# Kernel optimization log

Measured on AMD Instinct MI355X. Metric: run time of the kernel, lower is better.

Reference implementation:

```python
import math
import jax, jax.numpy as jnp
from jax import lax

D_MODEL = 1024
BATCH = 16
SEQ = 2048
DEPTH = 4

HEAD_DIM = 64
ROT_DIM = HEAD_DIM // 4
ROPE_THETA = 500000.0
BLOCK = 128
NORM_EPS = 1e-6

RWKV_HEADS = 6
RWKV_WIDTH = RWKV_HEADS * HEAD_DIM
DECAY_RANK = 64
ICL_RANK = 64
GN_EPS = 64e-5
DECAY_SCALE = math.exp(-0.5)

DSA_HEADS = 4
DSA_WIDTH = DSA_HEADS * HEAD_DIM
IDX_HEADS = 8
IDX_DIM = 32
IDX_ROT_DIM = IDX_DIM // 4
DSA_TOPK = 256

DIL_WINDOWS = (128, 512, 2048)
DIL_RATES = (1, 4, 16)
DIL_GROUPS = 3
DIL_HEADS_PER_GROUP = 2
DIL_HEADS = DIL_GROUPS * DIL_HEADS_PER_GROUP
DIL_WIDTH = DIL_HEADS * HEAD_DIM

MIX_WIDTH = RWKV_WIDTH + DSA_WIDTH + DIL_WIDTH
PLE_DIM = 256

RWKV_COLS = (RWKV_WIDTH, RWKV_WIDTH, RWKV_WIDTH, RWKV_WIDTH, DECAY_RANK, ICL_RANK)
RWKV_IN_WIDTH = 4 * RWKV_WIDTH + DECAY_RANK + ICL_RANK
DSA_COLS = (DSA_WIDTH, HEAD_DIM, HEAD_DIM, IDX_HEADS * IDX_DIM, IDX_DIM, IDX_HEADS, DSA_WIDTH)
DSA_IN_WIDTH = 2 * DSA_WIDTH + 2 * HEAD_DIM + IDX_HEADS * IDX_DIM + IDX_DIM + IDX_HEADS
DIL_COLS = (DIL_WIDTH, DIL_WIDTH, DIL_WIDTH, DIL_WIDTH)
DIL_IN_WIDTH = 4 * DIL_WIDTH
IN_COLS = RWKV_IN_WIDTH + DSA_IN_WIDTH + DIL_IN_WIDTH


def rms_norm(x, g):
    xf = x.astype(jnp.float32)
    y = xf * lax.rsqrt(jnp.mean(xf * xf, axis=-1, keepdims=True) + NORM_EPS)
    return (y * g.astype(jnp.float32)).astype(x.dtype)


def split_cols(z, widths):
    out, off = [], 0
    for w in widths:
        out.append(z[..., off:off + w])
        off += w
    return out


def rope_tables(seq, rot_dim):
    half = rot_dim // 2
    inv = ROPE_THETA ** (-jnp.arange(half, dtype=jnp.float32) / half)
    ang = jnp.arange(seq, dtype=jnp.float32)[:, None] * inv[None, :]
    return jnp.cos(ang), jnp.sin(ang)


def partial_rope(x, cos, sin):
    half = cos.shape[-1]
    c = cos[None, :, None, :].astype(x.dtype)
    s = sin[None, :, None, :].astype(x.dtype)
    x1, x2, rest = x[..., :half], x[..., half:2 * half], x[..., 2 * half:]
    return jnp.concatenate([x1 * c - x2 * s, x2 * c + x1 * s, rest], axis=-1)


def token_shift_mix(z, mu):
    prev = jnp.pad(z, ((0, 0), (1, 0), (0, 0)))[:, :-1]
    return z + (prev - z) * mu


def rwkv7_branch(z, mu, w0, w_up, a0, a_up, k_k, k_a, r_k, ln_g, ln_b):
    B, S, _ = z.shape
    f32 = jnp.float32
    z = token_shift_mix(z, mu)
    r, k, v, g, wd, ad = split_cols(z, RWKV_COLS)
    heads = lambda t: t.astype(f32).reshape(B, S, RWKV_HEADS, HEAD_DIM)
    per_head = lambda t: t.astype(f32).reshape(RWKV_HEADS, HEAD_DIM)
    w = jnp.exp(-DECAY_SCALE * jax.nn.sigmoid((w0 + jnp.tanh(wd) @ w_up).astype(f32)))
    a = jax.nn.sigmoid((a0 + ad @ a_up).astype(f32))
    r, k, v, w, a = heads(r), heads(k), heads(v), heads(w), heads(a)
    kk = k * per_head(k_k)
    kk = kk / jnp.maximum(jnp.linalg.norm(kk, axis=-1, keepdims=True), 1e-12)
    k = k * (1.0 + (a - 1.0) * per_head(k_a))

    def step(state, inp):
        r_t, w_t, k_t, v_t, kk_t, a_t = inp
        sa = jnp.einsum('bhvk,bhk->bhv', state, -kk_t)
        state = (state * w_t[:, :, None, :]
                 + sa[..., None] * (kk_t * a_t)[:, :, None, :]
                 + v_t[..., None] * k_t[:, :, None, :])
        return state, jnp.einsum('bhvk,bhk->bhv', state, r_t)

    seq_first = lambda t: jnp.moveaxis(t, 1, 0)
    s0 = jnp.zeros((B, RWKV_HEADS, HEAD_DIM, HEAD_DIM), f32)
    _, y = lax.scan(step, s0, (seq_first(r), seq_first(w), seq_first(k), seq_first(v), seq_first(kk), seq_first(a)))
    y = jnp.moveaxis(y, 0, 1)
    mean = jnp.mean(y, axis=-1, keepdims=True)
    var = jnp.mean(jnp.square(y - mean), axis=-1, keepdims=True)
    y = ((y - mean) * lax.rsqrt(var + GN_EPS)).reshape(B, S, RWKV_WIDTH) * ln_g.astype(f32) + ln_b.astype(f32)
    bonus = jnp.sum(r * k * r_k.astype(f32), axis=-1, keepdims=True) * v
    y = y + bonus.reshape(B, S, RWKV_WIDTH)
    return (y * jax.nn.silu(g.astype(f32))).astype(z.dtype)


def dsa_branch(z, cos, sin, icos, isin):
    B, S, _ = z.shape
    f32 = jnp.float32
    q, k, v, iq, ik, iw, g = split_cols(z, DSA_COLS)
    q = partial_rope(q.reshape(B, S, DSA_HEADS, HEAD_DIM), cos, sin)
    k = partial_rope(k[:, :, None, :], cos, sin)[:, :, 0]
    iq = partial_rope(iq.reshape(B, S, IDX_HEADS, IDX_DIM), icos, isin)
    ik = partial_rope(ik[:, :, None, :], icos, isin)[:, :, 0]
    iw = iw * (IDX_HEADS ** -0.5)
    topk = min(DSA_TOPK, S // 4)
    nb = S // BLOCK
    key_pos = jnp.arange(S)
    gather = jax.vmap(lambda table, idx: table[idx])

    def block_fn(args):
        qb, iqb, iwb, start = args
        qpos = start + jnp.arange(BLOCK)
        sc = jnp.einsum('bqhd,bsd->bqhs', iqb, ik).astype(f32) * (IDX_DIM ** -0.5)
        sc = jnp.einsum('bqhs,bqh->bqs', jax.nn.relu(sc), iwb.astype(f32))
        sc = jnp.where((key_pos[None, :] <= qpos[:, None])[None], sc, -jnp.inf)
        _, idx = lax.top_k(sc, topk)
        valid = idx <= qpos[None, :, None]
        ks = gather(k, idx)
        vs = gather(v, idx)
        att = jnp.einsum('bqhd,bqkd->bqhk', qb, ks).astype(f32) * (HEAD_DIM ** -0.5)
        att = jnp.where(valid[:, :, None, :], att, -jnp.inf)
        probs = jax.nn.softmax(att, axis=-1).astype(vs.dtype)
        return jnp.einsum('bqhk,bqkd->bqhd', probs, vs)

    blocks = lambda t: jnp.moveaxis(t.reshape(B, nb, BLOCK, *t.shape[2:]), 1, 0)
    out = lax.map(block_fn, (blocks(q), blocks(iq), blocks(iw), jnp.arange(nb) * BLOCK))
    out = jnp.moveaxis(out, 0, 1).reshape(B, S, DSA_WIDTH)
    return out * jax.nn.silu(g)


def banded_attention(q, k, v, max_steps):
    N, n, H, dh = q.shape
    nb = -(-n // BLOCK)
    pad = nb * BLOCK - n
    to_blocks = lambda t: jnp.pad(t, ((0, 0), (0, pad), (0, 0), (0, 0))).reshape(N, nb, BLOCK, H, dh)
    qb, kb, vb = to_blocks(q), to_blocks(k), to_blocks(v)
    prev = lambda t: jnp.concatenate([jnp.zeros_like(t[:, :1]), t[:, :-1]], axis=1)
    kc = jnp.concatenate([prev(kb), kb], axis=2)
    vc = jnp.concatenate([prev(vb), vb], axis=2)
    s = jnp.einsum('nbqhd,nbkhd->nbhqk', qb, kc).astype(jnp.float32) * (HEAD_DIM ** -0.5)
    qi = jnp.arange(BLOCK)[:, None] + BLOCK
    kj = jnp.arange(2 * BLOCK)[None, :]
    dist = qi - kj
    band = (dist >= 0) & (dist <= max_steps)
    has_prev = (jnp.arange(nb)[:, None, None] > 0) | (kj[None] >= BLOCK)
    mask = band[None] & has_prev
    s = jnp.where(mask[None, :, None], s, -jnp.inf)
    m = jnp.max(s, axis=-1, keepdims=True)
    e = jnp.exp(s - m)
    l = jnp.sum(e, axis=-1, keepdims=True)
    o = jnp.einsum('nbhqk,nbkhd->nbqhd', (e / l).astype(v.dtype), vc)
    lse = (m + jnp.log(l))[..., 0]
    o = o.reshape(N, nb * BLOCK, H, dh)[:, :n]
    lse = jnp.moveaxis(lse, 2, 3).reshape(N, nb * BLOCK, H)[:, :n]
    return o, lse


def dilated_group(q, k, v, rate, steps):
    B, S, H, dh = q.shape
    n = S // rate
    to_res = lambda t: jnp.swapaxes(t.reshape(B, n, rate, H, dh), 1, 2).reshape(B * rate, n, H, dh)
    o, lse = banded_attention(to_res(q), to_res(k), to_res(v), steps)
    o = jnp.swapaxes(o.reshape(B, rate, n, H, dh), 1, 2).reshape(B, S, H, dh)
    lse = jnp.swapaxes(lse.reshape(B, rate, n, H), 1, 2).reshape(B, S, H)
    return o, lse


def dilated_branch(z, cos, sin):
    B, S, _ = z.shape
    q, k, v, g = split_cols(z, DIL_COLS)
    heads = lambda t: t.reshape(B, S, DIL_HEADS, HEAD_DIM)
    q = partial_rope(heads(q), cos, sin)
    k = partial_rope(heads(k), cos, sin)
    v = heads(v)
    outs, lses = [], []
    for gi in range(DIL_GROUPS):
        hs = slice(gi * DIL_HEADS_PER_GROUP, (gi + 1) * DIL_HEADS_PER_GROUP)
        o, lse = dilated_group(q[:, :, hs], k[:, :, hs], v[:, :, hs], DIL_RATES[gi], DIL_WINDOWS[gi] // DIL_RATES[gi])
        outs.append(o)
        lses.append(lse)
    o = jnp.stack(outs, axis=2)
    alpha = jax.nn.softmax(jnp.stack(lses, axis=2), axis=2)
    o = (o * alpha[..., None].astype(o.dtype)).reshape(B, S, DIL_WIDTH)
    return o * jax.nn.silu(g)


def setup_inputs(seed: int = 0) -> dict:
    key = jax.random.key(seed)
    ks = jax.random.split(key, 20)
    f32 = jnp.float32
    nrm = lambda kk, shape, scale: scale * jax.random.normal(kk, shape, f32)
    L = DEPTH
    return {
        'x': nrm(ks[0], (BATCH, SEQ, D_MODEL), 1.0),
        'p': nrm(ks[1], (DEPTH, BATCH, SEQ, PLE_DIM), 1.0),
        'norm_g': 1.0 + nrm(ks[2], (L, D_MODEL), 0.05),
        'w_in': nrm(ks[3], (L, D_MODEL, IN_COLS), D_MODEL ** -0.5),
        'tshift_mu': jax.random.uniform(ks[4], (L, RWKV_IN_WIDTH), f32),
        'rwkv_w0': jax.random.uniform(ks[5], (L, RWKV_WIDTH), f32, -6.0, 1.0),
        'rwkv_w_up': nrm(ks[6], (L, DECAY_RANK, RWKV_WIDTH), DECAY_RANK ** -0.5),
        'rwkv_a0': nrm(ks[7], (L, RWKV_WIDTH), 0.5),
        'rwkv_a_up': nrm(ks[8], (L, ICL_RANK, RWKV_WIDTH), ICL_RANK ** -0.5),
        'rwkv_k_k': 0.85 + nrm(ks[9], (L, RWKV_WIDTH), 0.05),
        'rwkv_k_a': 1.0 + nrm(ks[10], (L, RWKV_WIDTH), 0.05),
        'rwkv_r_k': nrm(ks[11], (L, RWKV_HEADS, HEAD_DIM), 0.1),
        'rwkv_ln_g': 1.0 + nrm(ks[12], (L, RWKV_WIDTH), 0.05),
        'rwkv_ln_b': nrm(ks[13], (L, RWKV_WIDTH), 0.01),
        'w_out': nrm(ks[14], (L, MIX_WIDTH, D_MODEL), 0.5 * MIX_WIDTH ** -0.5),
        'ple_norm_g': 1.0 + nrm(ks[15], (L, D_MODEL), 0.05),
        'ple_w_gate': nrm(ks[16], (L, D_MODEL, D_MODEL), D_MODEL ** -0.5),
        'ple_w_proj': nrm(ks[17], (L, PLE_DIM, D_MODEL), 0.5 * PLE_DIM ** -0.5),
        'final_norm_g': 1.0 + nrm(ks[18], (D_MODEL,), 0.05),
    }


def reference(x, p, norm_g, w_in, tshift_mu, rwkv_w0, rwkv_w_up, rwkv_a0, rwkv_a_up, rwkv_k_k, rwkv_k_a,
              rwkv_r_k, rwkv_ln_g, rwkv_ln_b, w_out, ple_norm_g, ple_w_gate, ple_w_proj, final_norm_g):
    S = x.shape[1]
    cos, sin = rope_tables(S, ROT_DIM)
    icos, isin = rope_tables(S, IDX_ROT_DIM)
    for i in range(DEPTH):
        h = rms_norm(x, norm_g[i])
        z = h @ w_in[i]
        z_a, z_b, z_c = split_cols(z, (RWKV_IN_WIDTH, DSA_IN_WIDTH, DIL_IN_WIDTH))
        y_a = rwkv7_branch(z_a, tshift_mu[i], rwkv_w0[i], rwkv_w_up[i], rwkv_a0[i], rwkv_a_up[i],
                           rwkv_k_k[i], rwkv_k_a[i], rwkv_r_k[i], rwkv_ln_g[i], rwkv_ln_b[i])
        y_b = dsa_branch(z_b, cos, sin, icos, isin)
        y_c = dilated_branch(z_c, cos, sin)
        y = jnp.concatenate([y_a, y_b, y_c], axis=-1)
        x = x + y @ w_out[i]
        gate = jax.nn.sigmoid(rms_norm(x, ple_norm_g[i]) @ ple_w_gate[i])
        x = x + gate * (p[i] @ ple_w_proj[i])
    return rms_norm(x, final_norm_g)
```

## Files before the change

kernel.hip:

```cpp
#include <hip/hip_runtime.h>
#include <cstdio>
#include <cstdint>
#include <cmath>
#include <cstring>

constexpr int BATCH = 16, SEQ = 2048, DM = 1024, DEPTH = 4, MTOK = BATCH * SEQ;
constexpr int ZP = 4136;
constexpr int NPAD = 4352;
constexpr int ZA_R = 0, ZA_K = 384, ZA_V = 768, ZA_G = 1152, ZA_WD = 1536, ZA_AD = 1600;
constexpr int ZB_Q = 1664, ZB_K = 1920, ZB_V = 1984, ZB_IQ = 2048, ZB_IK = 2304, ZB_IW = 2336, ZB_G = 2344;
constexpr int ZC_Q = 2600, ZC_K = 2984, ZC_V = 3368, ZC_G = 3752;
constexpr float LOG2E = 1.4426950408889634f;
constexpr float QSCALE = 0.125f * LOG2E;
constexpr float IQSCALE = 0.17677669529663687f;
constexpr float IWSCALE = 0.35355339059327373f;
constexpr float NORM_EPS = 1e-6f, GN_EPS = 64e-5f;
constexpr float DECAY_SCALE = 0.6065306597126334f;

typedef unsigned short bf16_t;
typedef short bf16x8 __attribute__((ext_vector_type(8)));
typedef float f32x4 __attribute__((ext_vector_type(4)));
typedef float f32x16 __attribute__((ext_vector_type(16)));
typedef unsigned u32x4 __attribute__((ext_vector_type(4)));
typedef unsigned u32x2 __attribute__((ext_vector_type(2)));

__device__ __forceinline__ unsigned f2bf(float f) { unsigned u = __builtin_bit_cast(unsigned, f); return (u + 0x7fffu + ((u >> 16) & 1u)) >> 16; }
__device__ __forceinline__ unsigned pk2(float lo, float hi) { return f2bf(lo) | (f2bf(hi) << 16); }
__device__ __forceinline__ float bf2f(unsigned short b) { return __builtin_bit_cast(float, (unsigned)b << 16); }
__device__ __forceinline__ float bflo(unsigned w) { return __builtin_bit_cast(float, w << 16); }
__device__ __forceinline__ float bfhi(unsigned w) { return __builtin_bit_cast(float, w & 0xffff0000u); }
__device__ __forceinline__ float sigmoidf_(float x) { return 1.0f / (1.0f + __expf(-x)); }
__device__ __forceinline__ int opaque_tid() { int t = threadIdx.x; asm volatile("" : "+v"(t)); return t; }
__device__ __forceinline__ float wave_sum(float v) {
#pragma unroll
    for (int o = 1; o < 64; o <<= 1) v += __shfl_xor(v, o);
    return v;
}
__device__ __forceinline__ float wave_max(float v) {
#pragma unroll
    for (int o = 1; o < 64; o <<= 1) v = fmaxf(v, __shfl_xor(v, o));
    return v;
}

constexpr size_t MiB = 1u << 20;
constexpr size_t WS_CTL = 0;
constexpr size_t WS_TAB16 = 1 * MiB;
constexpr size_t WS_TABI = WS_TAB16 + 128 * 1024;
constexpr size_t WS_SSQA = WS_TABI + 64 * 1024;
constexpr size_t WS_SSQB = WS_SSQA + 2 * MiB;
constexpr size_t WS_W = 6 * MiB;
constexpr size_t W_LAYER = 14 * MiB, W_IN = 0, W_OUT = 8912896, W_GATE = W_OUT + 2 * MiB, W_PROJ = W_GATE + 2 * MiB, W_WUPT = W_PROJ + 512 * 1024, W_AUPT = W_WUPT + 48 * 1024;
constexpr size_t WS_BUFA = 62 * MiB;
constexpr size_t WS_BUFB = 126 * MiB;
constexpr size_t WS_PB = 190 * MiB;
constexpr size_t WS_Z = 206 * MiB;
constexpr size_t WS_Z_END = WS_Z + (size_t)MTOK * ZP * 2;
constexpr size_t WS_MISC = 465 * MiB;
constexpr size_t WS_END = 512 * MiB;
constexpr size_t MISC_LQ = 0, MISC_RG = 1 * MiB, MISC_RN = 2 * MiB, MISC_RB = 26 * MiB;
static_assert(W_AUPT + 48 * 1024 <= W_LAYER && WS_W + 4 * W_LAYER <= WS_BUFA && WS_Z_END <= WS_MISC, "ws map");
namespace pg8 {
#define PG8_LAS __attribute__((address_space(3)))
typedef unsigned short bf16_t;
typedef short bf16x8 __attribute__((ext_vector_type(8)));
typedef float f32x4 __attribute__((ext_vector_type(4)));
typedef unsigned u32x4 __attribute__((ext_vector_type(4)));
constexpr int BM = 256, BK = 64, HALF = 128, HTB = HALF * BK * 2  , STAGE_BYTES = 8 * HTB, NXCD = 8, WGM = 8;

__host__ __device__ __forceinline__ int lds_byte(int r, int c) { const int st = (r >> 4) * 2 + (c >> 5), rr = r & 15, cc = c & 31, ob = rr * 64 + cc * 2; return st * 1024 + (ob ^ (((ob >> 9) & 1) << 5)); }
__host__ __device__ __forceinline__ void stage_rc(int b, int& R, int& C) { const int st = b / 1024, sb = b % 1024, swz = sb ^ (((sb >> 9) & 1) << 5); R = (st >> 1) * 16 + swz / 64; C = (st & 1) * 32 + (swz % 64) / 2; }
__host__ __device__ __forceinline__ int perm32(int rho) { const int n = rho >> 4, i = rho & 15; return 8 * (i >> 2) + 4 * n + (i & 3); }

struct Unit { int pm, pn; };
struct Gemm { const bf16_t* A; const bf16_t* Bt; int M, N, K; };

struct StaticOrder {
    int nM, nN, nwg, G, c;
    __host__ __device__ void init(int M, int N, int G_, int c_) { nM = M / BM; nN = N / BM; nwg = nM * nN; G = G_; c = c_; }
    __host__ __device__ bool next(int i, Unit& u) const {
        const long L = (long)i * G + c; if (L >= nwg) return false;
        int wgid = (int)L; { const int q = nwg / NXCD, r = nwg % NXCD, xcd = wgid % NXCD, off = wgid / NXCD; wgid = (xcd < r ? xcd * (q + 1) : r * (q + 1) + (xcd - r) * q) + off; }
        const int nig = WGM * nN, gid = wgid / nig, fm = gid * WGM, gsz = (nM - fm) < WGM ? (nM - fm) : WGM;
        u.pm = fm + ((wgid % nig) % gsz); u.pn = (wgid % nig) / gsz; return true;
    }
    __device__ __forceinline__ void a_ready(const Unit&) const {}
    __device__ __forceinline__ void done(const Unit&) const {}
};

__device__ __forceinline__ unsigned cvt_pk_bf16(float lo, float hi) { unsigned r; asm volatile("v_cvt_pk_bf16_f32 %0, %1, %2" : "=v"(r) : "v"(lo), "v"(hi)); return r; }
template <class Epi, class Sched, bool ALIGN_EPI = false, bool SP2 = false>
__device__ __forceinline__ void gemm_phase(PG8_LAS unsigned char* lds, const Gemm g, const Sched& S, const Epi& E) {
    int tid_ = threadIdx.x; asm volatile("" : "+v"(tid_));
    const int tid = tid_, wid = __builtin_amdgcn_readfirstlane(tid >> 6), lane = tid & 63, wr = wid >> 2, wc = wid & 3, fr = lane & 15, fq = lane >> 4;
    const int K = g.K, nt = K / BK;
    unsigned voffA[2], voffB[2];
#pragma unroll
    for (int i = 0; i < 2; ++i) { int R, C; stage_rc(tid * 16 + i * 8192, R, C); const int Rb = Epi::PERM ? ((R & ~31) + perm32(R & 31)) : R;
        voffA[i] = (unsigned)(R * K + C) * 2u; voffB[i] = (unsigned)(Rb * K + C) * 2u; }
    const size_t kstep = (size_t)(BK * 2);
    const size_t hstep = (size_t)HALF * K * 2;
    const size_t tstep = 2 * hstep;
    const unsigned ldsw = (unsigned)wid * 1024u;
    const int aoff = lds_byte(wr * 64 + fr, fq * 8), boff = lds_byte(wc * 32 + fr, fq * 8);
#define PG8_SA(b, h) (((b) * 2 + (h)) * HTB)
#define PG8_SB(b, h) ((4 + (b) * 2 + (h)) * HTB)
#define PG8_STAGE(bufoff, gbase, voff) do { _Pragma("unroll") for (int _i = 0; _i < 2; ++_i) \
        __builtin_amdgcn_global_load_lds((const unsigned*)((const char*)(gbase) + (voff)[_i]), (PG8_LAS unsigned*)(lds + (bufoff) + ldsw + _i * 8192), 16, 0, 0); } while (0)
#define PG8_LDA(dst, b, h) do { _Pragma("unroll") for (int m = 0; m < 4; ++m) _Pragma("unroll") for (int k = 0; k < 2; ++k) dst[m][k] = *(const PG8_LAS bf16x8*)(lds + PG8_SA(b, h) + aoff + m * 2048 + k * 1024); } while (0)
#define PG8_LDB(dst, b, h) do { _Pragma("unroll") for (int n = 0; n < 2; ++n) _Pragma("unroll") for (int k = 0; k < 2; ++k) dst[n][k] = *(const PG8_LAS bf16x8*)(lds + PG8_SB(b, h) + boff + n * 2048 + k * 1024); } while (0)
#define PG8_MMA(ai, bj, At, Bt) do { __builtin_amdgcn_s_setprio(1); _Pragma("unroll") for (int m = 0; m < 4; ++m) _Pragma("unroll") for (int n = 0; n < 2; ++n) _Pragma("unroll") for (int k = 0; k < 2; ++k) \
        acc[ai][bj][m][n] = __builtin_amdgcn_mfma_f32_16x16x32_bf16(Bt[n][k], At[m][k], acc[ai][bj][m][n], 0, 0, 0); __builtin_amdgcn_s_setprio(0); } while (0)
#define PG8_WAIT_V(n) asm volatile("s_waitcnt vmcnt(" #n ")" ::: "memory")
#define PG8_WAIT_L(n) asm volatile("s_waitcnt lgkmcnt(" #n ")" ::: "memory")
#define PG8_BAR __builtin_amdgcn_s_barrier()
#define PG8_SCHED __builtin_amdgcn_sched_barrier(0)
    Unit cur, nxt; int ui = 0;
    if (!S.next(0, cur)) return;
    f32x4 acc[2][2][4][2];
#pragma unroll
    for (int a = 0; a < 2; ++a)
#pragma unroll
        for (int b = 0; b < 2; ++b)
#pragma unroll
            for (int m = 0; m < 4; ++m)
#pragma unroll
                for (int n = 0; n < 2; ++n) acc[a][b][m][n] = (f32x4){0.f, 0.f, 0.f, 0.f};
    bf16x8 At[4][2], B0[2][2], B1[2][2];
    const char* cA = (const char*)g.A + (size_t)cur.pm * tstep; const char* cB = (const char*)g.Bt + (size_t)cur.pn * tstep;
    S.a_ready(cur);
    if constexpr (SP2) {
        PG8_STAGE(PG8_SB(0, 0), cB, voffB); PG8_STAGE(PG8_SB(0, 1), cB + hstep, voffB); PG8_STAGE(PG8_SA(0, 0), cA, voffA); PG8_STAGE(PG8_SA(0, 1), cA + hstep, voffA);
        if (wr == 1) PG8_BAR;
        PG8_WAIT_V(2); PG8_BAR;
        PG8_STAGE(PG8_SB(1, 0), cB + kstep, voffB); PG8_STAGE(PG8_SA(1, 0), cA + kstep, voffA); PG8_STAGE(PG8_SB(1, 1), cB + hstep + kstep, voffB);
        PG8_WAIT_V(6); PG8_BAR;
    } else {
        PG8_STAGE(PG8_SB(0, 0), cB, voffB); PG8_STAGE(PG8_SA(0, 0), cA, voffA); PG8_STAGE(PG8_SB(0, 1), cB + hstep, voffB); PG8_STAGE(PG8_SA(0, 1), cA + hstep, voffA);
        if (wr == 1) PG8_BAR;
        PG8_WAIT_V(4); PG8_BAR;
        PG8_STAGE(PG8_SB(1, 0), cB + kstep, voffB); PG8_STAGE(PG8_SA(1, 0), cA + kstep, voffA); PG8_STAGE(PG8_SB(1, 1), cB + hstep + kstep, voffB);
        PG8_WAIT_V(6); PG8_BAR;
    }
    for (;;) {
        const bool has_next = S.next(ui + 1, nxt);
        const char* nA = has_next ? (const char*)g.A + (size_t)nxt.pm * tstep : cA; const char* nB = has_next ? (const char*)g.Bt + (size_t)nxt.pn * tstep : cB;
        for (int t = 0; t < nt; t += 2) {
            const bool last = (t == nt - 2);
            const char* a1 = cA + (size_t)(t + 1) * kstep;
            const char* a2 = last ? nA : cA + (size_t)(t + 2) * kstep; const char* b2 = last ? nB : cB + (size_t)(t + 2) * kstep;
            const char* a3 = a2 + kstep; const char* b3 = b2 + kstep;
            if (last && has_next) S.a_ready(nxt);
            if constexpr (SP2) {
            PG8_LDB(B0, 0, 0); PG8_LDB(B1, 0, 1); PG8_SCHED; PG8_LDA(At, 0, 0); PG8_STAGE(PG8_SA(1, 1), a1 + hstep, voffA);
            PG8_WAIT_V(8); PG8_WAIT_L(0); PG8_BAR; PG8_MMA(0, 0, At, B0); PG8_MMA(0, 1, At, B1); PG8_BAR; PG8_SCHED;
            PG8_LDA(At, 0, 1); PG8_STAGE(PG8_SB(0, 0), b2, voffB); PG8_STAGE(PG8_SB(0, 1), b2 + hstep, voffB); PG8_STAGE(PG8_SA(0, 0), a2, voffA);
            PG8_WAIT_V(8); PG8_WAIT_L(0); PG8_BAR; PG8_MMA(1, 0, At, B0); PG8_MMA(1, 1, At, B1); PG8_BAR; PG8_SCHED;
            PG8_LDB(B0, 1, 0); PG8_LDB(B1, 1, 1); PG8_SCHED; PG8_LDA(At, 1, 0); PG8_STAGE(PG8_SA(0, 1), a2 + hstep, voffA);
            PG8_WAIT_V(8); PG8_WAIT_L(0); PG8_BAR; PG8_MMA(0, 0, At, B0); PG8_MMA(0, 1, At, B1); PG8_BAR; PG8_SCHED;
            PG8_LDA(At, 1, 1); PG8_STAGE(PG8_SB(1, 0), b3, voffB); PG8_STAGE(PG8_SB(1, 1), b3 + hstep, voffB); PG8_STAGE(PG8_SA(1, 0), a3, voffA);
            PG8_WAIT_V(8); PG8_WAIT_L(0); PG8_BAR; PG8_MMA(1, 0, At, B0); PG8_MMA(1, 1, At, B1); PG8_BAR; PG8_SCHED;
            } else {
            PG8_LDB(B0, 0, 0); PG8_SCHED; PG8_LDA(At, 0, 0); PG8_STAGE(PG8_SA(1, 1), a1 + hstep, voffA);
            PG8_WAIT_L(8); PG8_BAR; PG8_WAIT_L(0); PG8_MMA(0, 0, At, B0); PG8_BAR; PG8_SCHED;
            PG8_LDB(B1, 0, 1); PG8_STAGE(PG8_SB(0, 0), b2, voffB);
            PG8_BAR; PG8_WAIT_L(0); PG8_MMA(0, 1, At, B1); PG8_BAR;
            PG8_LDA(At, 0, 1); PG8_STAGE(PG8_SA(0, 0), a2, voffA);
            PG8_BAR; PG8_WAIT_L(0); PG8_MMA(1, 0, At, B0); PG8_BAR; PG8_SCHED;
            PG8_STAGE(PG8_SB(0, 1), b2 + hstep, voffB);
            PG8_WAIT_V(6); PG8_BAR; PG8_MMA(1, 1, At, B1); PG8_BAR;
            PG8_LDB(B0, 1, 0); PG8_SCHED; PG8_LDA(At, 1, 0); PG8_STAGE(PG8_SA(0, 1), a2 + hstep, voffA);
            PG8_WAIT_L(8); PG8_BAR; PG8_WAIT_L(0); PG8_MMA(0, 0, At, B0); PG8_BAR; PG8_SCHED;
            PG8_LDB(B1, 1, 1); PG8_STAGE(PG8_SB(1, 0), b3, voffB);
            PG8_BAR; PG8_WAIT_L(0); PG8_MMA(0, 1, At, B1); PG8_BAR;
            PG8_LDA(At, 1, 1); PG8_STAGE(PG8_SA(1, 0), a3, voffA);
            PG8_BAR; PG8_WAIT_L(0); PG8_MMA(1, 0, At, B0); PG8_BAR; PG8_SCHED;
            PG8_STAGE(PG8_SB(1, 1), b3 + hstep, voffB);
            PG8_WAIT_V(6); PG8_BAR; PG8_MMA(1, 1, At, B1); PG8_BAR;
            }
        }
        if constexpr (ALIGN_EPI) { if (wr == 0) PG8_BAR; }
        if constexpr (!Epi::AFTER_DRAIN) { E(acc, cur, wr, wc, fr, fq); S.done(cur); }
        if (!has_next) break;
#pragma unroll
        for (int a = 0; a < 2; ++a)
#pragma unroll
            for (int b = 0; b < 2; ++b)
#pragma unroll
                for (int m = 0; m < 4; ++m)
#pragma unroll
                    for (int n = 0; n < 2; ++n) acc[a][b][m][n] = (f32x4){0.f, 0.f, 0.f, 0.f};
        cur = nxt; cA = nA; cB = nB; ++ui;
        if constexpr (ALIGN_EPI) { if (wr == 1) PG8_BAR; }
    }
    PG8_WAIT_V(0);
    if constexpr (!ALIGN_EPI) { if (wr == 0) PG8_BAR; }
    PG8_BAR;
    if constexpr (Epi::AFTER_DRAIN) { E.fused(acc, cur, wr, wc, fr, fq, lds, wid, lane); S.done(cur); }
#undef PG8_SA
#undef PG8_SB
#undef PG8_STAGE
#undef PG8_LDA
#undef PG8_LDB
#undef PG8_MMA
#undef PG8_WAIT_V
#undef PG8_WAIT_L
#undef PG8_BAR
#undef PG8_SCHED
}
}
#define GAS __attribute__((address_space(1)))
#define LAS __attribute__((address_space(3)))

__device__ __forceinline__ int zcol_src(int n, float& sc) {
    sc = 1.f;
    if (n < ZB_Q) return n;
    if (n < ZB_K) { int o = n - ZB_Q, h = o >> 6, d = o & 63; sc = QSCALE; if (d < 16) d = (d >> 1) + 8 * (d & 1); return ZB_Q + h * 64 + d; }
    if (n < ZB_V) { int d = n - ZB_K; if (d < 16) d = (d >> 1) + 8 * (d & 1); return ZB_K + d; }
    if (n < ZB_IQ) return n;
    if (n < ZB_IK) { int o = n - ZB_IQ, h = o >> 5, d = o & 31; sc = IQSCALE; if (d < 8) d = (d >> 1) + 4 * (d & 1); return ZB_IQ + h * 32 + d; }
    if (n < ZB_IW) { int d = n - ZB_IK; if (d < 8) d = (d >> 1) + 4 * (d & 1); return ZB_IK + d; }
    if (n < ZB_G) { sc = IWSCALE; return n; }
    if (n < ZC_Q) return n;
    if (n < ZC_K) { int o = n - ZC_Q, h = o >> 6, d = o & 63; sc = QSCALE; if (d < 16) d = (d >> 1) + 8 * (d & 1); return ZC_Q + h * 64 + d; }
    if (n < ZC_V) { int o = n - ZC_K, h = o >> 6, d = o & 63; if (d < 16) d = (d >> 1) + 8 * (d & 1); return ZC_K + h * 64 + d; }
    return n;
}

template <bool ZMAP>
__device__ __forceinline__ void transpose_item(const float* __restrict__ W, int K, int NW, bf16_t* WT, const float* __restrict__ kscale, LAS float* scr, int item, int nblk, int lane) {
    const int kb = item / nblk, nb = item % nblk, k0 = 64 * kb, n0 = 32 * nb;
    const int ncol = n0 + (lane & 31);
#pragma unroll 8
    for (int i = 0; i < 32; ++i) { const int kk = 2 * i + (lane >> 5);
        float v = 0.f; if (ncol < NW) { v = W[(size_t)(k0 + kk) * NW + ncol]; if (kscale) v *= kscale[k0 + kk]; }
        scr[kk * 33 + (lane & 31)] = v; }
    asm volatile("s_waitcnt lgkmcnt(0)" ::: "memory");
    const int c = lane & 7;
#pragma unroll
    for (int j = 0; j < 4; ++j) { const int n = (lane >> 3) + 8 * j; int sl = n; float sc = 1.f;
        if (ZMAP) { if (n0 + n < NW) sl = zcol_src(n0 + n, sc) - n0; else { sl = n; sc = 0.f; } }
        const LAS float* s = scr + (8 * c) * 33 + sl;
        u32x4 o; o.x = pk2(s[0 * 33] * sc, s[1 * 33] * sc); o.y = pk2(s[2 * 33] * sc, s[3 * 33] * sc); o.z = pk2(s[4 * 33] * sc, s[5 * 33] * sc); o.w = pk2(s[6 * 33] * sc, s[7 * 33] * sc);
        *(u32x4*)(WT + (size_t)(n0 + n) * K + k0 + 8 * c) = o; }
    asm volatile("s_waitcnt lgkmcnt(0)" ::: "memory");
}

struct PrepArgs { const float* w_in; const float* norm_g; const float* w_out; const float* ple_g; const float* w_gate; const float* w_proj; const float* w_up; const float* a_up; unsigned char* ws; };

__device__ __forceinline__ void prep_weights(const PrepArgs& a, int gw, int ngw, LAS float* scr, int lane) {
    constexpr int I_IN = 16 * (NPAD / 32), I_SQ = 16 * 32, I_PJ = 4 * 32, I_UP = 12, I_LAYER = I_IN + 2 * I_SQ + I_PJ + 2 * I_UP;
    for (int it = gw; it < DEPTH * I_LAYER; it += ngw) {
        const int L = it / I_LAYER; int r = it % I_LAYER;
        unsigned char* wl = a.ws + WS_W + (size_t)L * W_LAYER;
        if (r < I_IN) { transpose_item<true>(a.w_in + (size_t)L * DM * ZP, DM, ZP, (bf16_t*)(wl + W_IN), a.norm_g + L * DM, scr, r, NPAD / 32, lane); continue; } r -= I_IN;
        if (r < I_SQ) { transpose_item<false>(a.w_out + (size_t)L * DM * DM, DM, DM, (bf16_t*)(wl + W_OUT), nullptr, scr, r, 32, lane); continue; } r -= I_SQ;
        if (r < I_SQ) { transpose_item<false>(a.w_gate + (size_t)L * DM * DM, DM, DM, (bf16_t*)(wl + W_GATE), a.ple_g + L * DM, scr, r, 32, lane); continue; } r -= I_SQ;
        if (r < I_PJ) { transpose_item<false>(a.w_proj + (size_t)L * 256 * DM, 256, DM, (bf16_t*)(wl + W_PROJ), nullptr, scr, r, 32, lane); continue; } r -= I_PJ;
        if (r < I_UP) { transpose_item<false>(a.w_up + (size_t)L * 64 * 384, 64, 384, (bf16_t*)(wl + W_WUPT), nullptr, scr, r, 12, lane); continue; } r -= I_UP;
        transpose_item<false>(a.a_up + (size_t)L * 64 * 384, 64, 384, (bf16_t*)(wl + W_AUPT), nullptr, scr, r, 12, lane);
    }
}

__device__ __forceinline__ void sincos_d(float ang, float& c, float& s) {
    const double a = (double)ang; const double n = rint(a * 0.63661977236758134308);
    double r = fma(-n, 1.57079632679489655800e+00, a); r = fma(-n, 6.12323399573676603587e-17, r);
    const double r2 = r * r;
    double sp = r2 * (1.0 / 6227020800.0) - 1.0 / 39916800.0; sp = sp * r2 + 1.0 / 362880.0; sp = sp * r2 - 1.0 / 5040.0; sp = sp * r2 + 1.0 / 120.0; sp = sp * r2 - 1.0 / 6.0; sp = sp * r2 * r + r;
    double cp = r2 * (1.0 / 479001600.0) - 1.0 / 3628800.0; cp = cp * r2 + 1.0 / 40320.0; cp = cp * r2 - 1.0 / 720.0; cp = cp * r2 + 1.0 / 24.0; cp = cp * r2 - 0.5; cp = cp * r2 + 1.0;
    const int q = ((int)n) & 3;
    const double sv = (q == 0) ? sp : (q == 1) ? cp : (q == 2) ? -sp : -cp;
    const double cv = (q == 0) ? cp : (q == 1) ? -sp : (q == 2) ? -cp : sp;
    c = (float)cv; s = (float)sv;
}
__device__ __forceinline__ void prep_tables(unsigned char* ws, int gtid, int nthreads) {
    const float inv8[8] = {1.0f, 0.1939227432012558f, 0.03760603070259094f, 0.007292664609849453f, 0.0014142135623842478f, 0.00027424818836152554f, 5.318296098266728e-05f, 1.0313386155758053e-05f};
    float* t16 = (float*)(ws + WS_TAB16); float* tI = (float*)(ws + WS_TABI);
    for (int e = gtid; e < SEQ * 8; e += nthreads) { const int pos = e >> 3, i = e & 7;
        float iv = inv8[0];
#pragma unroll
        for (int j = 1; j < 8; ++j) iv = (i == j) ? inv8[j] : iv;
        float c, s; sincos_d((float)pos * iv, c, s); t16[pos * 16 + i] = c; t16[pos * 16 + 8 + i] = s;
        if ((i & 1) == 0) { const int i4 = i >> 1; tI[pos * 8 + i4] = c; tI[pos * 8 + 4 + i4] = s; }
    }
}
__device__ __forceinline__ void x_row_to_bf16(const float* xrow, bf16_t* orow, float* ssq, int lane) {
    const f32x4* xr = (const f32x4*)xrow + lane;
    unsigned long long* o8 = (unsigned long long*)orow + lane;
#pragma unroll
    for (int j = 0; j < 4; ++j) { const f32x4 v = xr[64 * j];
        float s = (v.x * v.x + v.y * v.y) + (v.z * v.z + v.w * v.w);
        o8[64 * j] = (unsigned long long)pk2(v.x, v.y) | ((unsigned long long)pk2(v.z, v.w) << 32);
        s += __shfl_xor(s, 1); s += __shfl_xor(s, 2); s += __shfl_xor(s, 4); s += __shfl_xor(s, 8);
        if ((lane & 15) == 0) ssq[4 * j + (lane >> 4)] = s; }
}
__device__ __forceinline__ float row_rstd(const float* ssq_row) {
    const f32x4 a = *(const f32x4*)ssq_row, b = *(const f32x4*)(ssq_row + 4), c = *(const f32x4*)(ssq_row + 8), d = *(const f32x4*)(ssq_row + 12);
    const float s = ((a.x + a.y) + (a.z + a.w)) + ((b.x + b.y) + (b.z + b.w)) + ((c.x + c.y) + (c.z + c.w)) + ((d.x + d.y) + (d.z + d.w));
    return 1.0f / sqrtf(s * (1.0f / DM) + NORM_EPS);
}
namespace epi {
using pg8::Unit; using pg8::BM; using pg8::HALF;
__device__ __forceinline__ u32x4 pack8(const f32x4& a, const f32x4& b) { u32x4 w; w.x = pg8::cvt_pk_bf16(a[0], a[1]); w.y = pg8::cvt_pk_bf16(a[2], a[3]); w.z = pg8::cvt_pk_bf16(b[0], b[1]); w.w = pg8::cvt_pk_bf16(b[2], b[3]); return w; }
__device__ __forceinline__ int rope_class(int c0, int& fb) {
    fb = 0; int o;
    if (c0 >= ZB_Q && c0 < ZB_V) { o = (c0 - ZB_Q) & 63; if (o < 16) { fb = o >> 1; return 1; } return 0; }
    if (c0 >= ZB_IQ && c0 < ZB_IW) { o = (c0 - ZB_IQ) & 31; return o == 0 ? 2 : 0; }
    if (c0 >= ZC_Q && c0 < ZC_V) { o = (c0 - ZC_Q) & 63; if (o < 16) { fb = o >> 1; return 1; } return 0; }
    return 0;
}
struct EpiInProj {
    static constexpr bool PERM = true, AFTER_DRAIN = false;
    bf16_t* Z; const float* ssq; const float* tab16; const float* tabI;
    __device__ __forceinline__ void operator()(const f32x4 (&acc)[2][2][4][2], const Unit& u, int wr, int wc, int fr, int fq) const {
        const int row0 = u.pm * BM + wr * 64 + fr;
        const int c00 = u.pn * BM + wc * 32 + 8 * fq, c01 = c00 + HALF;
        int fb0, fb1; const int rc0 = rope_class(c00, fb0), rc1 = rope_class(c01, fb1);
#pragma unroll
        for (int ai = 0; ai < 2; ++ai)
#pragma unroll
            for (int m = 0; m < 4; ++m) {
                const int row = row0 + ai * HALF + m * 16;
                const float rs = row_rstd(ssq + (size_t)row * 16);
                const int pos = row & (SEQ - 1);
#pragma unroll
                for (int bj = 0; bj < 2; ++bj) {
                    const int c0 = bj ? c01 : c00, rc = bj ? rc1 : rc0, fb = bj ? fb1 : fb0;
                    if (c0 >= ZP) continue;
                    f32x4 v0 = acc[ai][bj][m][0] * rs, v1 = acc[ai][bj][m][1] * rs;
                    if (rc) {
                        const float* tp = (rc == 1) ? tab16 + pos * 16 + fb : tabI + pos * 8;
                        const f32x4 c = *(const f32x4*)tp, s = *(const f32x4*)(tp + (rc == 1 ? 8 : 4));
                        f32x4 a0, a1;
                        a0[0] = v0[0] * c[0] - v0[1] * s[0]; a0[1] = v0[1] * c[0] + v0[0] * s[0];
                        a0[2] = v0[2] * c[1] - v0[3] * s[1]; a0[3] = v0[3] * c[1] + v0[2] * s[1];
                        a1[0] = v1[0] * c[2] - v1[1] * s[2]; a1[1] = v1[1] * c[2] + v1[0] * s[2];
                        a1[2] = v1[2] * c[3] - v1[3] * s[3]; a1[3] = v1[3] * c[3] + v1[2] * s[3];
                        v0 = a0; v1 = a1;
                    }
                    *(u32x4*)(Z + (size_t)row * ZP + c0) = pack8(v0, v1);
                }
                asm volatile("" ::: "memory");
            }
    }
};
struct EpiOutProj {
    static constexpr bool PERM = true, AFTER_DRAIN = false;
    const float* xin; float* xout; bf16_t* xb; float* ssq_out;
    __device__ __forceinline__ void operator()(const f32x4 (&acc)[2][2][4][2], const Unit& u, int wr, int wc, int fr, int fq) const {
        const int row0 = u.pm * BM + wr * 64 + fr;
#pragma unroll
        for (int ai = 0; ai < 2; ++ai)
#pragma unroll
            for (int m = 0; m < 4; ++m) {
                const int row = row0 + ai * HALF + m * 16; float sq = 0.f;
#pragma unroll
                for (int bj = 0; bj < 2; ++bj) {
                    const size_t off = (size_t)row * DM + u.pn * BM + bj * HALF + wc * 32 + 8 * fq;
                    const f32x4 x0 = *(const f32x4*)(xin + off) + acc[ai][bj][m][0], x1 = *(const f32x4*)(xin + off + 4) + acc[ai][bj][m][1];
                    *(f32x4*)(xout + off) = x0; *(f32x4*)(xout + off + 4) = x1;
                    *(u32x4*)(xb + off) = pack8(x0, x1);
                    sq += ((x0[0] * x0[0] + x0[1] * x0[1]) + (x0[2] * x0[2] + x0[3] * x0[3])) + ((x1[0] * x1[0] + x1[1] * x1[1]) + (x1[2] * x1[2] + x1[3] * x1[3]));
                }
                sq += __shfl_xor(sq, 16); sq += __shfl_xor(sq, 32);
                if (fq == 0) ssq_out[(size_t)row * 16 + u.pn * 4 + wc] = sq;
            }
    }
};
struct EpiGate {
    static constexpr bool PERM = true, AFTER_DRAIN = false;
    float* xio; const float* pp; bf16_t* xb; const float* ssq_in; float* ssq_out;
    __device__ __forceinline__ void operator()(const f32x4 (&acc)[2][2][4][2], const Unit& u, int wr, int wc, int fr, int fq) const {
        const int row0 = u.pm * BM + wr * 64 + fr;
#pragma unroll
        for (int ai = 0; ai < 2; ++ai)
#pragma unroll
            for (int m = 0; m < 4; ++m) {
                const int row = row0 + ai * HALF + m * 16; float sq = 0.f;
                const float rs = row_rstd(ssq_in + (size_t)row * 16);
#pragma unroll
                for (int bj = 0; bj < 2; ++bj) {
                    const size_t off = (size_t)row * DM + u.pn * BM + bj * HALF + wc * 32 + 8 * fq;
                    f32x4 g0 = acc[ai][bj][m][0] * rs, g1 = acc[ai][bj][m][1] * rs;
#pragma unroll
                    for (int i = 0; i < 4; ++i) { g0[i] = 1.0f / (1.0f + __expf(-g0[i])); g1[i] = 1.0f / (1.0f + __expf(-g1[i])); }
                    const f32x4 x0 = *(const f32x4*)(xio + off) + g0 * *(const f32x4*)(pp + off), x1 = *(const f32x4*)(xio + off + 4) + g1 * *(const f32x4*)(pp + off + 4);
                    *(f32x4*)(xio + off) = x0; *(f32x4*)(xio + off + 4) = x1;
                    *(u32x4*)(xb + off) = pack8(x0, x1);
                    sq += ((x0[0] * x0[0] + x0[1] * x0[1]) + (x0[2] * x0[2] + x0[3] * x0[3])) + ((x1[0] * x1[0] + x1[1] * x1[1]) + (x1[2] * x1[2] + x1[3] * x1[3]));
                }
                sq += __shfl_xor(sq, 16); sq += __shfl_xor(sq, 32);
                if (fq == 0) ssq_out[(size_t)row * 16 + u.pn * 4 + wc] = sq;
            }
    }
};
struct EpiF32 {
    static constexpr bool PERM = true, AFTER_DRAIN = false;
    float* C;
    __device__ __forceinline__ void operator()(const f32x4 (&acc)[2][2][4][2], const Unit& u, int wr, int wc, int fr, int fq) const {
        const int row0 = u.pm * BM + wr * 64 + fr;
#pragma unroll
        for (int ai = 0; ai < 2; ++ai)
#pragma unroll
            for (int m = 0; m < 4; ++m)
#pragma unroll
                for (int bj = 0; bj < 2; ++bj) {
                    const size_t off = (size_t)(row0 + ai * HALF + m * 16) * DM + u.pn * BM + bj * HALF + wc * 32 + 8 * fq;
                    *(f32x4*)(C + off) = acc[ai][bj][m][0]; *(f32x4*)(C + off + 4) = acc[ai][bj][m][1];
                }
    }
};
}
typedef GAS unsigned gu32;
#define RLX_AGENT __ATOMIC_RELAXED, __HIP_MEMORY_SCOPE_AGENT
#define XB_TMO      128
#define XB_XCNT(j)  (256  + 64 * (j))
#define XB_XSUB(j)  (1280 + 64 * (j))
#define XB_XGEN(j)  (2304 + 64 * (j))
#define XB_TOP      3328
#define XB_TOPGEN   3392
#define XCD_BAR_WORDS 3456
#define XB_SPIN_CAP (1u << 27)

__device__ __forceinline__ unsigned xb_ld(unsigned* p)              { return __hip_atomic_load(p, __ATOMIC_RELAXED, __HIP_MEMORY_SCOPE_AGENT); }
__device__ __forceinline__ unsigned xb_add(unsigned* p, unsigned v) { return __hip_atomic_fetch_add(p, v, __ATOMIC_RELAXED, __HIP_MEMORY_SCOPE_AGENT); }
__device__ __forceinline__ unsigned xb_xcc_id() { return (unsigned)__builtin_amdgcn_s_getreg((3 << 11) | 20) & 0xFu; }
#define XB_SPIN(cond, bar) do { unsigned _sp = 0; while (cond) { __builtin_amdgcn_s_sleep(1); \
    if ((++_sp & 255u) == 0u) { if (xb_ld(&(bar)[XB_TMO])) break; if (_sp > XB_SPIN_CAP) { atomicAdd(&(bar)[XB_TMO], 1u); break; } } } } while (0)

struct XcdBarrier {
    unsigned* bar; unsigned x;
    volatile LAS unsigned* st;
};

__device__ __forceinline__ XcdBarrier xcd_barrier_post(unsigned* bar, volatile LAS unsigned* st) {
    XcdBarrier b; b.bar = bar; b.x = xb_xcc_id(); b.st = st;
    if (threadIdx.x == 0) (void)xb_add(&bar[XB_XCNT(b.x)], 1u);
    return b;
}
__device__ __forceinline__ void xcd_barrier_complete(unsigned* bar, unsigned x, unsigned& nloc, unsigned& nx) {
    const unsigned G = gridDim.x * gridDim.y * gridDim.z;
    unsigned sum, cnt, mine, sp = 0u;
    for (;;) {
        sum = 0u; cnt = 0u; mine = 0u;
#pragma unroll
        for (unsigned j = 0; j < 16; ++j) { const unsigned c = xb_ld(&bar[XB_XCNT(j)]); sum += c; cnt += (c > 0u) ? 1u : 0u; mine = (j == x) ? c : mine; }
        if (sum == G) break;
        __builtin_amdgcn_s_sleep(1);
        if ((++sp & 255u) == 0u) { if (xb_ld(&bar[XB_TMO])) break; if (sp > XB_SPIN_CAP) { atomicAdd(&bar[XB_TMO], 1u); break; } }
    }
    nloc = mine > 0u ? mine : 1u; nx = cnt > 0u ? cnt : 1u;
}

__device__ __forceinline__ void xcd_barrier(const XcdBarrier& b) {
    asm volatile("s_waitcnt vmcnt(0)" ::: "memory");
    __syncthreads();
    if (threadIdx.x == 0) {
        unsigned* bar = b.bar;
        __builtin_amdgcn_s_waitcnt(0);
        unsigned nloc = b.st[0], nx = b.st[1];
        if (nloc == 0u) { xcd_barrier_complete(bar, b.x, nloc, nx); b.st[0] = nloc; b.st[1] = nx; }
        const unsigned old = xb_add(&bar[XB_XSUB(b.x)], 1u);
        const unsigned gen = old / nloc;
        if (old + 1u == (gen + 1u) * nloc) {
            __builtin_amdgcn_fence(__ATOMIC_RELEASE, "agent");
            asm volatile("s_waitcnt vmcnt(0)" ::: "memory");
            const unsigned og = xb_add(&bar[XB_TOP], 1u);
            const unsigned tg = og / nx;
            if (og + 1u == (tg + 1u) * nx) xb_add(&bar[XB_TOPGEN], 1u);
            else XB_SPIN(xb_ld(&bar[XB_TOPGEN]) == tg, bar);
            __builtin_amdgcn_fence(__ATOMIC_ACQUIRE, "agent");
            xb_add(&bar[XB_XGEN(b.x)], 1u);
            asm volatile("s_waitcnt vmcnt(0)" ::: "memory");
        } else {
            XB_SPIN(xb_ld(&bar[XB_XGEN(b.x)]) == gen, bar);
            __builtin_amdgcn_fence(__ATOMIC_ACQUIRE, "agent");
            asm volatile("s_waitcnt vmcnt(0)" ::: "memory");
        }
    }
    __syncthreads();
}
struct MixArgs { const bf16_t* Z; bf16_t* Y; const float* mu; const float* w0; const float* w_up; const float* a0; const float* a_up; const float* k_k; const float* k_a; const float* r_k; const float* ln_g; const float* ln_b; };

__device__ __forceinline__ void rwkv_seq_phase(const MixArgs& a, unsigned char* ldsb, int chain  ) {
    constexpr int TB = 16;
    typedef float (*arr_t)[64];
    const int tid0 = opaque_tid();
    float* base = (float*)(ldsb + (tid0 >> 8) * 40960);
    arr_t sr = (arr_t)(base), sw = (arr_t)(base + 1024), sk = (arr_t)(base + 2048), sv = (arr_t)(base + 3072), skk = (arr_t)(base + 4096), sb = (arr_t)(base + 5120), sg = (arr_t)(base + 6144), swd = (arr_t)(base + 7168), sad = (arr_t)(base + 8192), sy = (arr_t)(base + 9216);
    const int b = chain / 6, h = chain % 6, tid = tid0 & 255, lane = tid & 63, wv = tid >> 6;
    const int vrow = tid >> 2, kq = tid & 3;
    float st[16];
#pragma unroll
    for (int i = 0; i < 16; ++i) st[i] = 0.f;
    for (int t0 = 0; t0 < SEQ; t0 += TB) {
        for (int idx = tid; idx < TB * 64; idx += 256) {
            const int t = idx >> 6, c = idx & 63, tok = t0 + t;
            const bf16_t* zr = a.Z + (size_t)(b * SEQ + tok) * ZP; const bf16_t* zp = zr - ZP; const bool hp = tok > 0;
            auto mix = [&](int col) { const float cur = bf2f(zr[col]), prv = hp ? bf2f(zp[col]) : 0.f; return cur + (prv - cur) * a.mu[col]; };
            sr[t][c] = mix(ZA_R + h * 64 + c); sk[t][c] = mix(ZA_K + h * 64 + c); sv[t][c] = mix(ZA_V + h * 64 + c); sg[t][c] = mix(ZA_G + h * 64 + c);
            swd[t][c] = tanhf(mix(ZA_WD + c)); sad[t][c] = mix(ZA_AD + c);
        }
        __syncthreads();
        for (int idx = tid; idx < TB * 64; idx += 256) {
            const int t = idx >> 6, c = idx & 63, hc = h * 64 + c;
            float pw = a.w0[hc], pa = a.a0[hc];
            for (int j = 0; j < 64; ++j) { pw += swd[t][j] * a.w_up[j * 384 + hc]; pa += sad[t][j] * a.a_up[j * 384 + hc]; }
            const float w = __expf(-DECAY_SCALE * sigmoidf_(pw)), eta = sigmoidf_(pa);
            const float k = sk[t][c];
            sw[t][c] = w; sb[t][c] = eta; skk[t][c] = k * a.k_k[hc]; sk[t][c] = k * (1.f + (eta - 1.f) * a.k_a[hc]);
        }
        __syncthreads();
        for (int t = wv; t < TB; t += 4) {
            const float kr = skk[t][lane]; const float nrm = sqrtf(wave_sum(kr * kr)); const float kk = kr / fmaxf(nrm, 1e-12f);
            skk[t][lane] = kk; sb[t][lane] = kk * sb[t][lane];
        }
        __syncthreads();
        for (int t = 0; t < TB; ++t) {
            float sa = 0.f;
#pragma unroll
            for (int i = 0; i < 16; ++i) sa -= st[i] * skk[t][kq * 16 + i];
            sa += __shfl_xor(sa, 1); sa += __shfl_xor(sa, 2);
            const float vv = sv[t][vrow]; float yy = 0.f;
#pragma unroll
            for (int i = 0; i < 16; ++i) { const int kc = kq * 16 + i; st[i] = st[i] * sw[t][kc] + sa * sb[t][kc] + vv * sk[t][kc]; yy += st[i] * sr[t][kc]; }
            yy += __shfl_xor(yy, 1); yy += __shfl_xor(yy, 2);
            if (kq == 0) sy[t][vrow] = yy;
        }
        __syncthreads();
        for (int t = wv; t < TB; t += 4) {
            const int hc = h * 64 + lane;
            const float y = sy[t][lane]; const float mean = wave_sum(y) * (1.f / 64.f); const float d = y - mean; const float var = wave_sum(d * d) * (1.f / 64.f);
            const float yn = d * (1.0f / sqrtf(var + GN_EPS)) * a.ln_g[hc] + a.ln_b[hc];
            const float bonus = wave_sum(sr[t][lane] * sk[t][lane] * a.r_k[hc]) * sv[t][lane];
            const float g = sg[t][lane];
            a.Y[(size_t)(b * SEQ + t0 + t) * DM + hc] = (bf16_t)f2bf((yn + bonus) * g * sigmoidf_(g));
        }
        __syncthreads();
    }
}

__device__ __forceinline__ void dsa_simple_unit(const MixArgs& a, unsigned char* ldsb, int row) {
    const int tid0 = opaque_tid(); const int wv = tid0 >> 6, lane = tid0 & 63;
    typedef float (*a256_t)[256]; typedef float (*a8_t)[8]; typedef float (*p_t)[4][256]; typedef unsigned (*key_t)[SEQ]; typedef int (*idx_t)[256];
    a256_t s_iq = (a256_t)(ldsb); a256_t s_q = (a256_t)(ldsb + 8192); a8_t s_iw = (a8_t)(ldsb + 16384); idx_t s_idx = (idx_t)(ldsb + 16384 + 256); p_t s_p = (p_t)(ldsb + 16384 + 256 + 8192); key_t s_key = (key_t)(ldsb + 16384 + 256 + 8192 + 32768);
    const int b = row / SEQ, t = row % SEQ;
    __syncthreads();
    const bf16_t* zr = a.Z + (size_t)row * ZP; const bf16_t* zb = a.Z + (size_t)b * SEQ * ZP;
    for (int i = lane; i < 256; i += 64) { s_iq[wv][i] = bf2f(zr[ZB_IQ + i]); s_q[wv][i] = bf2f(zr[ZB_Q + i]); }
    if (lane < 8) s_iw[wv][lane] = bf2f(zr[ZB_IW + lane]);
    __syncthreads();
    const int nj = (t >> 6) + 1;
    for (int j = 0; j < nj; ++j) {
        const int s = lane + 64 * j; unsigned u = 0u;
        if (s <= t) {
            const u32x4* kp = (const u32x4*)(zb + (size_t)s * ZP + ZB_IK); float ik[32];
#pragma unroll
            for (int q4 = 0; q4 < 4; ++q4) { const u32x4 w = kp[q4];
                ik[q4 * 8 + 0] = bflo(w.x); ik[q4 * 8 + 1] = bfhi(w.x); ik[q4 * 8 + 2] = bflo(w.y); ik[q4 * 8 + 3] = bfhi(w.y); ik[q4 * 8 + 4] = bflo(w.z); ik[q4 * 8 + 5] = bfhi(w.z); ik[q4 * 8 + 6] = bflo(w.w); ik[q4 * 8 + 7] = bfhi(w.w); }
            float sc = 0.f;
#pragma unroll
            for (int hh = 0; hh < 8; ++hh) { float d = 0.f;
#pragma unroll
                for (int dd = 0; dd < 32; ++dd) d += s_iq[wv][hh * 32 + dd] * ik[dd];
                sc += s_iw[wv][hh] * fmaxf(d, 0.f); }
            const unsigned bits = __builtin_bit_cast(unsigned, sc);
            u = (bits & 0x80000000u) ? ~bits : (bits | 0x80000000u);
        }
        s_key[wv][s] = u;
    }
    __syncthreads();
    int nsel;
    if (t < 256) { for (int s = lane; s <= t; s += 64) s_idx[wv][s] = s; nsel = t + 1; }
    else {
        unsigned prefix = 0u;
        for (int bit = 31; bit >= 0; --bit) { const unsigned cand = prefix | (1u << bit); int cnt = 0;
            for (int j = 0; j < nj; ++j) cnt += __popcll(__ballot(s_key[wv][lane + 64 * j] >= cand));
            if (cnt >= 256) prefix = cand; }
        int ngt = 0;
        for (int j = 0; j < nj; ++j) ngt += __popcll(__ballot(s_key[wv][lane + 64 * j] > prefix));
        const int need = 256 - ngt; int nt = 0, ns = 0;
        for (int j = 0; j < nj; ++j) { const unsigned u = s_key[wv][lane + 64 * j];
            const unsigned long long mt = __ballot(u == prefix); const int trank = nt + __popcll(mt & ((1ull << lane) - 1ull));
            const bool sel = (u > prefix) || (u == prefix && trank < need);
            const unsigned long long ms = __ballot(sel); const int slot = ns + __popcll(ms & ((1ull << lane) - 1ull));
            if (sel) s_idx[wv][slot] = lane + 64 * j;
            nt += __popcll(mt); ns += __popcll(ms); }
        nsel = ns;
    }
    __syncthreads();
    float lg[4][4];
#pragma unroll
    for (int i = 0; i < 4; ++i) { const int slot = lane + 64 * i;
#pragma unroll
        for (int hh = 0; hh < 4; ++hh) lg[i][hh] = -INFINITY;
        if (slot < nsel) { const int s = s_idx[wv][slot]; const u32x4* kp = (const u32x4*)(zb + (size_t)s * ZP + ZB_K);
            float acc4[4] = {0.f, 0.f, 0.f, 0.f};
#pragma unroll
            for (int q8 = 0; q8 < 8; ++q8) { const u32x4 w = kp[q8]; float kv[8] = {bflo(w.x), bfhi(w.x), bflo(w.y), bfhi(w.y), bflo(w.z), bfhi(w.z), bflo(w.w), bfhi(w.w)};
#pragma unroll
                for (int hh = 0; hh < 4; ++hh)
#pragma unroll
                    for (int e = 0; e < 8; ++e) acc4[hh] += s_q[wv][hh * 64 + q8 * 8 + e] * kv[e]; }
#pragma unroll
            for (int hh = 0; hh < 4; ++hh) lg[i][hh] = acc4[hh]; } }
#pragma unroll
    for (int hh = 0; hh < 4; ++hh) {
        float m = fmaxf(fmaxf(lg[0][hh], lg[1][hh]), fmaxf(lg[2][hh], lg[3][hh])); m = wave_max(m);
        float p[4], l = 0.f;
#pragma unroll
        for (int i = 0; i < 4; ++i) { p[i] = exp2f(lg[i][hh] - m); l += p[i]; }
        l = wave_sum(l); const float rl = 1.f / l;
#pragma unroll
        for (int i = 0; i < 4; ++i) s_p[wv][hh][lane + 64 * i] = p[i] * rl;
    }
    __syncthreads();
    float o[4] = {0.f, 0.f, 0.f, 0.f};
    for (int slot = 0; slot < nsel; ++slot) { const int s = s_idx[wv][slot]; const float vv = bf2f(zb[(size_t)s * ZP + ZB_V + lane]);
#pragma unroll
        for (int hh = 0; hh < 4; ++hh) o[hh] += s_p[wv][hh][slot] * vv; }
#pragma unroll
    for (int hh = 0; hh < 4; ++hh) { const float g = bf2f(zr[ZB_G + hh * 64 + lane]); a.Y[(size_t)row * DM + 384 + hh * 64 + lane] = (bf16_t)f2bf(o[hh] * g * sigmoidf_(g)); }
}

__device__ __forceinline__ void dil_simple_unit(const MixArgs& a, unsigned char* ldsb, int wid) {
    const int tid0 = opaque_tid(); const int wv = tid0 >> 6, lane = tid0 & 63;
    typedef float (*q_t)[64]; typedef float (*pp_t)[192];
    q_t s_q = (q_t)(ldsb); pp_t s_p = (pp_t)(ldsb + 2048);
    const int row = wid >> 1, hg = wid & 1, b = row / SEQ, t = row % SEQ;
    const bf16_t* zr = a.Z + (size_t)row * ZP; const bf16_t* zb = a.Z + (size_t)b * SEQ * ZP;
    float og[3], lse[3];
#pragma unroll
    for (int gi = 0; gi < 3; ++gi) {
        const int head = gi * 2 + hg, rate = (gi == 0) ? 1 : (gi == 1) ? 4 : 16;
        const int ip = t / rate; const int nkeys = (ip < 128 ? ip : 128) + 1;
        __syncthreads();
        s_q[wv][lane] = bf2f(zr[ZC_Q + head * 64 + lane]);
        __syncthreads();
        float lg[3];
#pragma unroll
        for (int i = 0; i < 3; ++i) { const int j = lane + 64 * i; lg[i] = -INFINITY;
            if (j < nkeys) { const u32x4* kp = (const u32x4*)(zb + (size_t)(t - j * rate) * ZP + ZC_K + head * 64); float d = 0.f;
#pragma unroll
                for (int q8 = 0; q8 < 8; ++q8) { const u32x4 w = kp[q8]; const float kv[8] = {bflo(w.x), bfhi(w.x), bflo(w.y), bfhi(w.y), bflo(w.z), bfhi(w.z), bflo(w.w), bfhi(w.w)};
#pragma unroll
                    for (int e = 0; e < 8; ++e) d += s_q[wv][q8 * 8 + e] * kv[e]; }
                lg[i] = d; } }
        const float m = wave_max(fmaxf(fmaxf(lg[0], lg[1]), lg[2]));
        float p[3], l = 0.f;
#pragma unroll
        for (int i = 0; i < 3; ++i) { p[i] = exp2f(lg[i] - m); l += p[i]; }
        l = wave_sum(l); const float rl = 1.f / l;
#pragma unroll
        for (int i = 0; i < 3; ++i) s_p[wv][lane + 64 * i] = p[i] * rl;
        __syncthreads();
        float o = 0.f;
        for (int j = 0; j < nkeys; ++j) o += s_p[wv][j] * bf2f(zb[(size_t)(t - j * rate) * ZP + ZC_V + head * 64 + lane]);
        og[gi] = o; lse[gi] = m + log2f(l);
    }
    const float mx = fmaxf(fmaxf(lse[0], lse[1]), lse[2]);
    const float e0 = exp2f(lse[0] - mx), e1 = exp2f(lse[1] - mx), e2 = exp2f(lse[2] - mx); const float rs = 1.f / (e0 + e1 + e2);
    const float al[3] = {e0 * rs, e1 * rs, e2 * rs};
#pragma unroll
    for (int gi = 0; gi < 3; ++gi) { const int head = gi * 2 + hg; const float g = bf2f(zr[ZC_G + head * 64 + lane]);
        a.Y[(size_t)row * DM + 640 + head * 64 + lane] = (bf16_t)f2bf(og[gi] * al[gi] * g * sigmoidf_(g)); }
}
namespace dsa {
#define MFMA32(a, b, c) __builtin_amdgcn_mfma_f32_32x32x16_bf16((a), (b), (c), 0, 0, 0)
typedef short v4i16_t __attribute__((ext_vector_type(4)));
typedef short s16x4 __attribute__((ext_vector_type(4)));
constexpr int WAVE_LDS = 2048 + 4096;
__device__ __forceinline__ unsigned fkey(float f) { const unsigned b = __builtin_bit_cast(unsigned, f); return (b & 0x80000000u) ? ~b : (b | 0x80000000u); }
__device__ __forceinline__ float keyf(unsigned u) { const unsigned b = (u & 0x80000000u) ? (u & 0x7fffffffu) : ~u; return __builtin_bit_cast(float, b); }
__device__ __forceinline__ s16x4 vtr(const LAS unsigned char* p) { return __builtin_bit_cast(s16x4, __builtin_amdgcn_ds_read_tr16_b64_v4i16((LAS v4i16_t*)p)); }

__device__ __forceinline__ unsigned next_pivot(unsigned ulo, unsigned uhi, int clo, int chi, int n, int it) {
    unsigned p;
    if (it == 0) p = fkey(0.0f);
    else if (chi == 0) { const float f = keyf(ulo); p = fkey(f >= 0.f ? 2.f * f + 0.25f : 0.5f * f + 0.125f); }
    else if (clo == n) { const float f = keyf(uhi); p = fkey(f <= 0.f ? 2.f * f - 0.25f : 0.5f * f - 0.125f); }
    else { float fr = ((float)(clo - 256) + 0.5f) / (float)(clo - chi); fr = fminf(fmaxf(fr, 1.f / 32.f), 31.f / 32.f); p = ulo + (unsigned)((float)(uhi - ulo) * fr); }
    if ((it % 3 == 2 && clo != n && chi != 0) || !(p > ulo && p < uhi)) p = ulo + ((uhi - ulo) >> 1);
    return p;
}

__device__ __forceinline__ void dsa_unit(const MixArgs& a, unsigned char* ldsb, int b, int blk) {
    const int tid = opaque_tid(), lane = tid & 63, wave = __builtin_amdgcn_readfirstlane(tid >> 6), r32 = lane & 31, hi = lane >> 5;
    const GAS bf16_t* zb = (const GAS bf16_t*)a.Z + (size_t)b * SEQ * ZP;
    LAS unsigned char* wl = (LAS unsigned char*)ldsb + wave * WAVE_LDS;
    LAS unsigned* bm = (LAS unsigned*)wl;
    LAS unsigned char* vimg = wl + 2048;
    const int tw = blk * 64 + 8 * wave;
    f32x16 zero16;
#pragma unroll
    for (int i = 0; i < 16; ++i) zero16[i] = 0.f;
#pragma unroll 1
    for (int rnd = 0; rnd < 2; ++rnd) {
        const int tb = tw + 4 * rnd;
        const int qsub = 2 * ((r32 >> 2) & 1) + (r32 >> 4), head = (r32 & 3) + 4 * ((r32 >> 3) & 1);
        const GAS bf16_t* iqp = zb + (size_t)(tb + qsub) * ZP + ZB_IQ + head * 32 + 8 * hi;
        const bf16x8 aiq0 = *(const GAS bf16x8*)iqp, aiq1 = *(const GAS bf16x8*)(iqp + 16);
        const int tqA = tb + 2 * hi, tqB = tqA + 1;
        float wA[8], wB[8];
        { const u32x4 ua = *(const GAS u32x4*)(zb + (size_t)tqA * ZP + ZB_IW), ub = *(const GAS u32x4*)(zb + (size_t)tqB * ZP + ZB_IW);
          wA[0] = bflo(ua.x); wA[1] = bfhi(ua.x); wA[2] = bflo(ua.y); wA[3] = bfhi(ua.y); wA[4] = bflo(ua.z); wA[5] = bfhi(ua.z); wA[6] = bflo(ua.w); wA[7] = bfhi(ua.w);
          wB[0] = bflo(ub.x); wB[1] = bfhi(ub.x); wB[2] = bflo(ub.y); wB[3] = bfhi(ub.y); wB[4] = bflo(ub.z); wB[5] = bfhi(ub.z); wB[6] = bflo(ub.w); wB[7] = bfhi(ub.w); }
        unsigned scA[64], scB[64];
        const int dA = tqA - 32 * ((tb + 3) >> 5);
        const int Tmax = (tb + 3) >> 5;
        int Tm_s = Tmax, Tm_b = Tmax; asm volatile("" : "+s"(Tm_s), "+s"(Tm_b));
        const GAS bf16_t* kp = zb + (size_t)r32 * ZP + ZB_IK + 8 * hi;
        bf16x8 kb0[2], kb1[2];
#pragma unroll
        for (int i = 0; i < 2; ++i) { if (i <= Tm_s) { kb0[i] = *(const GAS bf16x8*)kp; kb1[i] = *(const GAS bf16x8*)(kp + 16); } kp += 32 * ZP; asm volatile("" : "+v"(kp)); }
#pragma unroll
        for (int T = 0; T < 64; ++T) {
            if (T <= Tm_s) {
                f32x16 c = MFMA32(aiq0, kb0[T & 1], zero16); c = MFMA32(aiq1, kb1[T & 1], c);
                if (T + 2 <= Tm_s) { kb0[T & 1] = *(const GAS bf16x8*)kp; kb1[T & 1] = *(const GAS bf16x8*)(kp + 16); }
                kp += 32 * ZP; asm volatile("" : "+v"(kp) :: "memory");
                float sA = 0.f, sB = 0.f;
#pragma unroll
                for (int r = 0; r < 8; ++r) { sA += wA[r] * fmaxf(c[r], 0.f); sB += wB[r] * fmaxf(c[8 + r], 0.f); }
                const bool last = (T == Tm_s);
                scA[T] = (!last || r32 <= dA) ? fkey(sA + 0.f) : 0u; scB[T] = (!last || r32 <= dA + 1) ? fkey(sB + 0.f) : 0u;
            } else { scA[T] = 0u; scB[T] = 0u; }
        }
        const int nA = tqA + 1, nB = tqB + 1;
        unsigned uloA = 1u, uhiA = 0xffffffffu, uloB = 1u, uhiB = 0xffffffffu; int cloA = nA, chiA = 0, cloB = nB, chiB = 0;
        bool doneA = nA <= 256, doneB = nB <= 256;
        unsigned thA = 1u, thB = 1u; int needA = 0, needB = 0;
        for (int it = 0; it < 200; ++it) {
            if (!doneA && uhiA - uloA <= 1u) { thA = uhiA; needA = 256 - chiA; doneA = true; }
            if (!doneB && uhiB - uloB <= 1u) { thB = uhiB; needB = 256 - chiB; doneB = true; }
            if (!__any(!doneA || !doneB)) break;
            const unsigned pA = doneA ? 0xffffffffu : next_pivot(uloA, uhiA, cloA, chiA, nA, it), pB = doneB ? 0xffffffffu : next_pivot(uloB, uhiB, cloB, chiB, nB, it);
            int ca = 0, cb = 0;
#pragma unroll
            for (int T = 0; T < 64; ++T) { ca += (scA[T] >= pA) ? 1 : 0; cb += (scB[T] >= pB) ? 1 : 0; }
            int pk = ca | (cb << 16);
            pk += __shfl_xor(pk, 1); pk += __shfl_xor(pk, 2); pk += __shfl_xor(pk, 4); pk += __shfl_xor(pk, 8); pk += __shfl_xor(pk, 16);
            ca = pk & 0xffff; cb = pk >> 16;
            if (!doneA) { if (ca == 256) { thA = pA; needA = 0; doneA = true; } else if (ca > 256) { uloA = pA; cloA = ca; } else { uhiA = pA; chiA = ca; } }
            if (!doneB) { if (cb == 256) { thB = pB; needB = 0; doneB = true; } else if (cb > 256) { uloB = pB; cloB = cb; } else { uhiB = pB; chiB = cb; } }
        }
        int rem0 = __builtin_amdgcn_readlane(needA, 0), rem1 = __builtin_amdgcn_readlane(needB, 0), rem2 = __builtin_amdgcn_readlane(needA, 32), rem3 = __builtin_amdgcn_readlane(needB, 32);
        const bool anytie = (rem0 | rem1 | rem2 | rem3) != 0;
        LAS unsigned* bmr = bm + 4 * rnd; asm volatile("" : "+v"(bmr));
#pragma unroll
        for (int T = 0; T < 64; ++T) {
            if (T <= Tm_b) {
                const unsigned long long mA = __ballot(scA[T] >= thA), mB = __ballot(scB[T] >= thB);
                unsigned m0 = (unsigned)mA, m2 = (unsigned)(mA >> 32), m1 = (unsigned)mB, m3 = (unsigned)(mB >> 32);
                if (anytie) {
                    const unsigned long long eA = __ballot(scA[T] == thA - 1u), eB = __ballot(scB[T] == thB - 1u);
                    unsigned e0 = (unsigned)eA, e2 = (unsigned)(eA >> 32), e1 = (unsigned)eB, e3 = (unsigned)(eB >> 32);
                    while (rem0 > 0 && e0) { const unsigned bit = e0 & (0u - e0); m0 |= bit; e0 ^= bit; --rem0; }
                    while (rem1 > 0 && e1) { const unsigned bit = e1 & (0u - e1); m1 |= bit; e1 ^= bit; --rem1; }
                    while (rem2 > 0 && e2) { const unsigned bit = e2 & (0u - e2); m2 |= bit; e2 ^= bit; --rem2; }
                    while (rem3 > 0 && e3) { const unsigned bit = e3 & (0u - e3); m3 |= bit; e3 ^= bit; --rem3; }
                }
                if (lane == 0) { u32x4 w; w.x = m0; w.y = m1; w.z = m2; w.w = m3; *(LAS u32x4*)(bmr + T * 8) = w; }
            }
        }
    }
    asm volatile("s_waitcnt lgkmcnt(0)" ::: "memory");
    const int qc = r32 >> 2, hc = r32 & 3;
    const size_t qrow = (size_t)(b * SEQ + tw + qc);
    bf16x8 bq[4];
#pragma unroll
    for (int s = 0; s < 4; ++s) bq[s] = *(const GAS bf16x8*)((const GAS bf16_t*)a.Z + qrow * ZP + ZB_Q + hc * 64 + 16 * s + 8 * hi);
    f32x16 o0 = zero16, o1 = zero16; float lsum = 0.f;
    const int Tend = (tw + 7) >> 5;
    const int g16 = lane >> 4, i16 = lane & 15, q4 = i16 >> 2, p4 = i16 & 3;
    const int vrd = ((g16 >> 1) * 4 + q4) * 64 + (16 * (g16 & 1) + 4 * p4) * 2;
    const int vwr_key = lane >> 3, vwr_ch = lane & 7;
    u32x4 vst[4]; bf16x8 ak[4];
    auto load_tile = [&](int T) {
#pragma unroll
        for (int s = 0; s < 4; ++s) ak[s] = *(const GAS bf16x8*)(zb + (size_t)(32 * T + r32) * ZP + ZB_K + 16 * s + 8 * hi);
#pragma unroll
        for (int i = 0; i < 4; ++i) vst[i] = *(const GAS u32x4*)(zb + (size_t)(32 * T + vwr_key + 8 * i) * ZP + ZB_V + 8 * vwr_ch);
    };
    load_tile(0);
#pragma unroll 1
    for (int T = 0; T <= Tend; ++T) {
#pragma unroll
        for (int i = 0; i < 4; ++i) *(LAS u32x4*)(vimg + (vwr_ch >> 2) * 2048 + (vwr_key + 8 * i) * 64 + (vwr_ch & 3) * 16) = vst[i];
        f32x16 sacc = MFMA32(ak[0], bq[0], zero16); sacc = MFMA32(ak[1], bq[1], sacc); sacc = MFMA32(ak[2], bq[2], sacc); sacc = MFMA32(ak[3], bq[3], sacc);
        const unsigned mw = bm[T * 8 + qc] >> (4 * hi);
        if (T < Tend) load_tile(T + 1);
        asm volatile("s_waitcnt lgkmcnt(0)" ::: "memory");
        s16x4 va[2][2][2];
#pragma unroll
        for (int dt = 0; dt < 2; ++dt)
#pragma unroll
            for (int s = 0; s < 2; ++s) { va[dt][s][0] = vtr(vimg + dt * 2048 + (16 * s) * 64 + vrd); va[dt][s][1] = vtr(vimg + dt * 2048 + (16 * s + 8) * 64 + vrd); }
        unsigned pw[8];
#pragma unroll
        for (int r = 0; r < 16; r += 2) {
            const float e0 = __builtin_amdgcn_exp2f(fminf(sacc[r], 64.f)), e1 = __builtin_amdgcn_exp2f(fminf(sacc[r + 1], 64.f));
            const int c0 = (r & 3) + 8 * (r >> 2), c1 = ((r + 1) & 3) + 8 * ((r + 1) >> 2);
            const float p0 = __builtin_bit_cast(float, __builtin_bit_cast(unsigned, e0) & (unsigned)__builtin_amdgcn_sbfe((int)mw, c0, 1));
            const float p1 = __builtin_bit_cast(float, __builtin_bit_cast(unsigned, e1) & (unsigned)__builtin_amdgcn_sbfe((int)mw, c1, 1));
            lsum += p0 + p1;
            pw[r >> 1] = pk2(p0, p1);
        }
        asm volatile("s_waitcnt lgkmcnt(0)" ::: "memory");
#pragma unroll
        for (int s = 0; s < 2; ++s) {
            u32x4 pv4; pv4.x = pw[4 * s]; pv4.y = pw[4 * s + 1]; pv4.z = pw[4 * s + 2]; pv4.w = pw[4 * s + 3];
            const bf16x8 pb = __builtin_bit_cast(bf16x8, pv4);
            const bf16x8 v0 = __builtin_shufflevector(va[0][s][0], va[0][s][1], 0, 1, 2, 3, 4, 5, 6, 7), v1 = __builtin_shufflevector(va[1][s][0], va[1][s][1], 0, 1, 2, 3, 4, 5, 6, 7);
            o0 = MFMA32(v0, pb, o0); o1 = MFMA32(v1, pb, o1);
        }
    }
    lsum += __shfl_xor(lsum, 32);
    const float rl = 1.0f / lsum;
    const GAS bf16_t* gp = (const GAS bf16_t*)a.Z + qrow * ZP + ZB_G + hc * 64; GAS bf16_t* yp = (GAS bf16_t*)a.Y + qrow * DM + 384 + hc * 64;
#pragma unroll
    for (int dt = 0; dt < 2; ++dt)
#pragma unroll
        for (int i = 0; i < 4; ++i) {
            const int d = 32 * dt + 8 * i + 4 * hi;
            const u32x2 gw = *(const GAS u32x2*)(gp + d);
            const float g0 = bflo(gw.x), g1 = bfhi(gw.x), g2 = bflo(gw.y), g3 = bfhi(gw.y);
            const f32x16& o = dt ? o1 : o0;
            u32x2 w; w.x = pk2(o[4 * i] * rl * g0 * sigmoidf_(g0), o[4 * i + 1] * rl * g1 * sigmoidf_(g1)); w.y = pk2(o[4 * i + 2] * rl * g2 * sigmoidf_(g2), o[4 * i + 3] * rl * g3 * sigmoidf_(g3));
            *(GAS u32x2*)(yp + d) = w;
        }
}
}
namespace dil {
using dsa::vtr; using dsa::s16x4;
__device__ __forceinline__ void dil_unit(const MixArgs& a, float* LQ, unsigned char* ldsb, int b, int gi, int u16) {
    const int tid = opaque_tid(), lane = tid & 63, wave = __builtin_amdgcn_readfirstlane(tid >> 6), r32 = lane & 31, hi = lane >> 5;
    const int rate = (gi == 0) ? 1 : (gi == 1) ? 4 : 16, nblk = 16 / rate, c = u16 / nblk, qb = u16 % nblk;
    const int head = gi * 2 + (wave >> 2), q0 = 128 * qb + 32 * (wave & 3);
    const GAS bf16_t* zb = (const GAS bf16_t*)a.Z + (size_t)b * SEQ * ZP;
    LAS unsigned char* vimg = (LAS unsigned char*)ldsb + wave * 4096;
    f32x16 zero16;
#pragma unroll
    for (int i = 0; i < 16; ++i) zero16[i] = 0.f;
    const size_t qrow = (size_t)b * SEQ + (size_t)(q0 + r32) * rate + c;
    bf16x8 bq[4];
#pragma unroll
    for (int s = 0; s < 4; ++s) bq[s] = *(const GAS bf16x8*)((const GAS bf16_t*)a.Z + qrow * ZP + ZC_Q + head * 64 + 16 * s + 8 * hi);
    f32x16 o0 = zero16, o1 = zero16; float lsum = 0.f;
    const int g16 = lane >> 4, i16 = lane & 15, q4 = i16 >> 2, p4 = i16 & 3;
    const int vrd = ((g16 >> 1) * 4 + q4) * 64 + (16 * (g16 & 1) + 4 * p4) * 2;
    const int vwr_key = lane >> 3, vwr_ch = lane & 7;
#pragma unroll 1
    for (int ti = 0; ti < 5; ++ti) {
        const int j0 = q0 - 128 + 32 * ti;
        if (j0 < 0) continue;
        bf16x8 ak[4]; u32x4 vst[4];
#pragma unroll
        for (int s = 0; s < 4; ++s) ak[s] = *(const GAS bf16x8*)(zb + ((size_t)(j0 + r32) * rate + c) * ZP + ZC_K + head * 64 + 16 * s + 8 * hi);
#pragma unroll
        for (int i = 0; i < 4; ++i) vst[i] = *(const GAS u32x4*)(zb + ((size_t)(j0 + vwr_key + 8 * i) * rate + c) * ZP + ZC_V + head * 64 + 8 * vwr_ch);
#pragma unroll
        for (int i = 0; i < 4; ++i) *(LAS u32x4*)(vimg + (vwr_ch >> 2) * 2048 + (vwr_key + 8 * i) * 64 + (vwr_ch & 3) * 16) = vst[i];
        f32x16 sacc = MFMA32(ak[0], bq[0], zero16); sacc = MFMA32(ak[1], bq[1], sacc); sacc = MFMA32(ak[2], bq[2], sacc); sacc = MFMA32(ak[3], bq[3], sacc);
        asm volatile("s_waitcnt lgkmcnt(0)" ::: "memory");
        s16x4 va[2][2][2];
#pragma unroll
        for (int dt = 0; dt < 2; ++dt)
#pragma unroll
            for (int s = 0; s < 2; ++s) { va[dt][s][0] = vtr(vimg + dt * 2048 + (16 * s) * 64 + vrd); va[dt][s][1] = vtr(vimg + dt * 2048 + (16 * s + 8) * 64 + vrd); }
        const int dbase = q0 + r32 - j0 - 4 * hi;
        unsigned pw[8];
#pragma unroll
        for (int r = 0; r < 16; r += 2) {
            const int d0 = dbase - ((r & 3) + 8 * (r >> 2)), d1 = dbase - (((r + 1) & 3) + 8 * ((r + 1) >> 2));
            float p0 = __builtin_amdgcn_exp2f(fminf(sacc[r], 64.f)), p1 = __builtin_amdgcn_exp2f(fminf(sacc[r + 1], 64.f));
            p0 = ((unsigned)d0 <= 128u) ? p0 : 0.f; p1 = ((unsigned)d1 <= 128u) ? p1 : 0.f;
            lsum += p0 + p1;
            pw[r >> 1] = pk2(p0, p1);
        }
        asm volatile("s_waitcnt lgkmcnt(0)" ::: "memory");
#pragma unroll
        for (int s = 0; s < 2; ++s) {
            u32x4 pv4; pv4.x = pw[4 * s]; pv4.y = pw[4 * s + 1]; pv4.z = pw[4 * s + 2]; pv4.w = pw[4 * s + 3];
            const bf16x8 pb = __builtin_bit_cast(bf16x8, pv4);
            const bf16x8 v0 = __builtin_shufflevector(va[0][s][0], va[0][s][1], 0, 1, 2, 3, 4, 5, 6, 7), v1 = __builtin_shufflevector(va[1][s][0], va[1][s][1], 0, 1, 2, 3, 4, 5, 6, 7);
            o0 = MFMA32(v0, pb, o0); o1 = MFMA32(v1, pb, o1);
        }
    }
    lsum += __shfl_xor(lsum, 32);
    if (hi == 0) LQ[qrow * 8 + head] = lsum;
    GAS bf16_t* yp = (GAS bf16_t*)a.Y + qrow * DM + 640 + head * 64;
#pragma unroll
    for (int dt = 0; dt < 2; ++dt)
#pragma unroll
        for (int i = 0; i < 4; ++i) {
            const int d = 32 * dt + 8 * i + 4 * hi; const f32x16& o = dt ? o1 : o0;
            u32x2 w; w.x = pk2(o[4 * i], o[4 * i + 1]); w.y = pk2(o[4 * i + 2], o[4 * i + 3]);
            *(GAS u32x2*)(yp + d) = w;
        }
}
__device__ __forceinline__ void dil_merge_row(const MixArgs& a, const float* LQ, size_t row, int lane) {
    GAS bf16_t* yp = (GAS bf16_t*)a.Y + row * DM + 640; const GAS bf16_t* gp = (const GAS bf16_t*)a.Z + row * ZP + ZC_G;
    const float* lq = LQ + row * 8;
    const float L0 = lq[0] + lq[2] + lq[4], L1 = lq[1] + lq[3] + lq[5];
#pragma unroll
    for (int j = 0; j < 3; ++j) {
        const int col = 128 * j + 2 * lane, head = col >> 6; const float rl = 1.0f / ((head & 1) ? L1 : L0);
        const unsigned ow = *(const GAS unsigned*)(yp + col), gw = *(const GAS unsigned*)(gp + col);
        const float g0 = bflo(gw), g1 = bfhi(gw);
        *(GAS unsigned*)(yp + col) = pk2(bflo(ow) * rl * g0 * sigmoidf_(g0), bfhi(ow) * rl * g1 * sigmoidf_(g1));
    }
}
}
namespace rwkv {
using dsa::vtr; using dsa::s16x4;
constexpr int IP = 144;
constexpr int IMG = 64 * IP;
constexpr int S_WD = 0 * IMG, S_AD = 1 * IMG, S_V = 2 * IMG, S_AT = 3 * IMG, S_BH = 4 * IMG, S_KH = 5 * IMG, S_RT = 6 * IMG, S_KB = 7 * IMG, S_BB = 8 * IMG, S_ARB = 9 * IMG, S_AH = 10 * IMG, S_UV = 11 * IMG;
constexpr int S_AAK = S_WD, S_ARK = S_AD, S_TT = S_BH, S_W1 = S_KH;
constexpr int F_AAB = 12 * IMG;
constexpr int F_LG = S_ARB;
constexpr int F_TOT = F_AAB + 16384;
static_assert(F_TOT + 512 <= 131072 && F_LG + 16384 <= F_AAB, "rwkv LDS map");

struct RArgs { const float* mu; const float* w0; const float* a0; const float* k_k; const float* k_a; const float* r_k; const float* ln_g; const float* ln_b;
               const bf16_t* wupT; const bf16_t* aupT; bf16_t* RQ; bf16_t* RM; bf16_t* RN; float* RG; float* RB; };

__device__ __forceinline__ bf16x8 rowfrag(const LAS unsigned char* img, int r0, int k0, int r32, int hi) { return *(const LAS bf16x8*)(img + (r0 + r32) * IP + (k0 + 8 * hi) * 2); }
__device__ __forceinline__ bf16x8 colfrag(const LAS unsigned char* img, int c0, int k0, int lane) {
    const int g16 = lane >> 4, i16 = lane & 15;
    const LAS unsigned char* p = img + (k0 + 8 * (g16 >> 1) + (i16 >> 2)) * IP + (c0 + 16 * (g16 & 1) + 4 * (i16 & 3)) * 2;
    const s16x4 lo = vtr(p), hi4 = vtr(p + 4 * IP);
    return __builtin_shufflevector(lo, hi4, 0, 1, 2, 3, 4, 5, 6, 7);
}
__device__ __forceinline__ bf16x8 colfrag_perm(const LAS unsigned char* img, int c0, int k0, int lane) {
    const int g16 = lane >> 4, i16 = lane & 15;
    const LAS unsigned char* p = img + (k0 + 4 * (g16 >> 1) + (i16 >> 2)) * IP + (c0 + 16 * (g16 & 1) + 4 * (i16 & 3)) * 2;
    const s16x4 lo = vtr(p), hi4 = vtr(p + 8 * IP);
    return __builtin_shufflevector(lo, hi4, 0, 1, 2, 3, 4, 5, 6, 7);
}
__device__ __forceinline__ bf16x8 rowfrag_f32(const LAS float* img, int r0, int k0, int r32, int hi) {
    const LAS f32x4* p = (const LAS f32x4*)(img + (r0 + r32) * 64 + k0 + 8 * hi); const f32x4 a = p[0], b = p[1];
    u32x4 w; w.x = pk2(a[0], a[1]); w.y = pk2(a[2], a[3]); w.z = pk2(b[0], b[1]); w.w = pk2(b[2], b[3]); return __builtin_bit_cast(bf16x8, w);
}
__device__ __forceinline__ void store_T(LAS unsigned char* imgT, const f32x16& c, int r0, int c0, int r32, int hi) {
#pragma unroll
    for (int g = 0; g < 4; ++g) { u32x2 w; w.x = pk2(c[4 * g], c[4 * g + 1]); w.y = pk2(c[4 * g + 2], c[4 * g + 3]); *(LAS u32x2*)(imgT + (c0 + r32) * IP + (r0 + 8 * g + 4 * hi) * 2) = w; }
}
__device__ __forceinline__ void store_T_global(GAS bf16_t* gT  , const f32x16& c, int r0, int c0, int r32, int hi) {
#pragma unroll
    for (int g = 0; g < 4; ++g) { u32x2 w; w.x = pk2(c[4 * g], c[4 * g + 1]); w.y = pk2(c[4 * g + 2], c[4 * g + 3]); *(GAS u32x2*)(gT + (c0 + r32) * 64 + r0 + 8 * g + 4 * hi) = w; }
}
__device__ __forceinline__ f32x16 zero16() { f32x16 z;
#pragma unroll
    for (int i = 0; i < 16; ++i) z[i] = 0.f;
    return z; }
#define WSYNC() asm volatile("s_waitcnt lgkmcnt(0)" ::: "memory")
#define BAR() do { asm volatile("s_waitcnt lgkmcnt(0)" ::: "memory"); __syncthreads(); } while (0)

__device__ __forceinline__ void rwkv_chunk_unit(const MixArgs& a, const RArgs& ra, unsigned char* ldsb, int b, int h, int ck) {
    const int tid = opaque_tid(), lane = tid & 63, wave = __builtin_amdgcn_readfirstlane(tid >> 6), r32 = lane & 31, hi = lane >> 5;
    LAS unsigned char* L = (LAS unsigned char*)ldsb;
    LAS float* fETA = (LAS float*)(L + F_AAB); LAS float* fAAB = fETA; LAS float* fLG = (LAS float*)(L + F_LG); LAS float* fTOT = (LAS float*)(L + F_TOT);
    const int t0 = ck * 64;
    const size_t row0 = (size_t)b * SEQ + t0;
    const int unit = (b * 6 + h) * 32 + ck;
    const int et = tid >> 3, ec = (tid & 7) * 8, hc = h * 64 + ec;
    float r8[8], k8[8];
    {
        const GAS bf16_t* zr = (const GAS bf16_t*)a.Z + (row0 + et) * ZP; const bool hp = (t0 + et) > 0;
        auto mix8 = [&](int col, float* out) {
            const u32x4 cw = *(const GAS u32x4*)(zr + col); u32x4 pw; pw.x = pw.y = pw.z = pw.w = 0u; if (hp) pw = *(const GAS u32x4*)(zr - ZP + col);
            const f32x4 m0 = *(const f32x4*)(ra.mu + col), m1 = *(const f32x4*)(ra.mu + col + 4);
            const float cv[8] = {bflo(cw.x), bfhi(cw.x), bflo(cw.y), bfhi(cw.y), bflo(cw.z), bfhi(cw.z), bflo(cw.w), bfhi(cw.w)};
            const float pv[8] = {bflo(pw.x), bfhi(pw.x), bflo(pw.y), bfhi(pw.y), bflo(pw.z), bfhi(pw.z), bflo(pw.w), bfhi(pw.w)};
            const float mv[8] = {m0[0], m0[1], m0[2], m0[3], m1[0], m1[1], m1[2], m1[3]};
#pragma unroll
            for (int i = 0; i < 8; ++i) out[i] = cv[i] + (pv[i] - cv[i]) * mv[i];
        };
        float v8[8], wd8[8], ad8[8];
        mix8(ZA_R + hc, r8); mix8(ZA_K + hc, k8); mix8(ZA_V + hc, v8); mix8(ZA_WD + ec, wd8); mix8(ZA_AD + ec, ad8);
#pragma unroll
        for (int i = 0; i < 8; ++i) wd8[i] = tanhf(wd8[i]);
        u32x4 w;
        w.x = pk2(wd8[0], wd8[1]); w.y = pk2(wd8[2], wd8[3]); w.z = pk2(wd8[4], wd8[5]); w.w = pk2(wd8[6], wd8[7]); *(LAS u32x4*)(L + S_WD + et * IP + ec * 2) = w;
        w.x = pk2(ad8[0], ad8[1]); w.y = pk2(ad8[2], ad8[3]); w.z = pk2(ad8[4], ad8[5]); w.w = pk2(ad8[6], ad8[7]); *(LAS u32x4*)(L + S_AD + et * IP + ec * 2) = w;
        w.x = pk2(v8[0], v8[1]); w.y = pk2(v8[2], v8[3]); w.z = pk2(v8[4], v8[5]); w.w = pk2(v8[6], v8[7]); *(LAS u32x4*)(L + S_V + et * IP + ec * 2) = w;
    }
    BAR();
    const int q = wave & 3, tr = q >> 1, tc = q & 1, grp = wave >> 2;
    {
        const LAS unsigned char* Aimg = L + (grp ? S_AD : S_WD);
        const GAS bf16_t* Bg = (const GAS bf16_t*)(grp ? ra.aupT : ra.wupT) + (size_t)(h * 64 + 32 * tc + r32) * 64 + 8 * hi;
        f32x16 acc = zero16();
#pragma unroll
        for (int s = 0; s < 4; ++s) acc = MFMA32(rowfrag(Aimg, 32 * tr, 16 * s, r32, hi), *(const GAS bf16x8*)(Bg + 16 * s), acc);
        const int c = 32 * tc + r32; const float bias = grp ? ra.a0[h * 64 + c] : ra.w0[h * 64 + c];
        if (grp == 0) {
            float x[16], gs[4];
#pragma unroll
            for (int i = 0; i < 16; ++i) x[i] = -DECAY_SCALE * sigmoidf_(acc[i] + bias);
#pragma unroll
            for (int g = 0; g < 4; ++g) gs[g] = (x[4 * g] + x[4 * g + 1]) + (x[4 * g + 2] + x[4 * g + 3]);
            float run = 0.f;
#pragma unroll
            for (int g = 0; g < 4; ++g) { const float other = __shfl_xor(gs[g], 32); float base = run + (hi ? other : 0.f); run += gs[g] + other;
#pragma unroll
                for (int j = 0; j < 4; ++j) { base += x[4 * g + j]; fLG[(32 * tr + 8 * g + 4 * hi + j) * 64 + c] = base; } }
            if (tr == 0 && hi == 0) fTOT[c] = run;
        } else {
#pragma unroll
            for (int i = 0; i < 16; ++i) fETA[(32 * tr + (i & 3) + 8 * (i >> 2) + 4 * hi) * 64 + c] = sigmoidf_(acc[i] + bias);
        }
    }
    BAR();
    {
        const f32x4 l0 = *(const LAS f32x4*)(fLG + et * 64 + ec), l1 = *(const LAS f32x4*)(fLG + et * 64 + ec + 4);
        f32x4 p0 = {0.f, 0.f, 0.f, 0.f}, p1 = p0; if (et > 0) { p0 = *(const LAS f32x4*)(fLG + (et - 1) * 64 + ec); p1 = *(const LAS f32x4*)(fLG + (et - 1) * 64 + ec + 4); }
        const f32x4 e0 = *(const LAS f32x4*)(fETA + et * 64 + ec), e1 = *(const LAS f32x4*)(fETA + et * 64 + ec + 4);
        const f32x4 z0 = *(const LAS f32x4*)(fLG + 63 * 64 + ec), z1 = *(const LAS f32x4*)(fLG + 63 * 64 + ec + 4);
        const f32x4 u0 = *(const LAS f32x4*)(fTOT + ec), u1 = *(const LAS f32x4*)(fTOT + ec + 4);
        float lg[8] = {l0[0], l0[1], l0[2], l0[3], l1[0], l1[1], l1[2], l1[3]}, lp[8] = {p0[0], p0[1], p0[2], p0[3], p1[0], p1[1], p1[2], p1[3]};
        const float eta[8] = {e0[0], e0[1], e0[2], e0[3], e1[0], e1[1], e1[2], e1[3]}, tot[8] = {u0[0], u0[1], u0[2], u0[3], u1[0], u1[1], u1[2], u1[3]};
        float lC[8] = {z0[0], z0[1], z0[2], z0[3], z1[0], z1[1], z1[2], z1[3]};
        float kk[8], kp[8], ss = 0.f, bsum = 0.f;
#pragma unroll
        for (int i = 0; i < 8; ++i) {
            if (et >= 32) lg[i] += tot[i]; if (et >= 33) lp[i] += tot[i]; lC[i] += tot[i];
            kk[i] = k8[i] * ra.k_k[hc + i]; ss += kk[i] * kk[i];
            kp[i] = k8[i] * (1.f + (eta[i] - 1.f) * ra.k_a[hc + i]); bsum += r8[i] * kp[i] * ra.r_k[hc + i];
        }
        ss += __shfl_xor(ss, 1); ss += __shfl_xor(ss, 2); ss += __shfl_xor(ss, 4);
        bsum += __shfl_xor(bsum, 1); bsum += __shfl_xor(bsum, 2); bsum += __shfl_xor(bsum, 4);
        const float rn = 1.0f / fmaxf(sqrtf(ss), 1e-12f);
        if ((tid & 7) == 0) ra.RB[(row0 + et) * 8 + h] = bsum;
        float at[8], bh[8], kh[8], rt[8], kb[8], bb[8];
#pragma unroll
        for (int i = 0; i < 8; ++i) {
            const float kn = kk[i] * rn, bv = kn * eta[i];
            const float ig = __expf(-lg[i]), gC = __expf(lC[i] - lg[i]);
            at[i] = -kn * __expf(lp[i]); bh[i] = bv * ig; kh[i] = kp[i] * ig; rt[i] = r8[i] * __expf(lg[i]); kb[i] = kp[i] * gC; bb[i] = bv * gC;
        }
        if (et == 63) { f32x4 g0 = {__expf(lC[0]), __expf(lC[1]), __expf(lC[2]), __expf(lC[3])}, g1 = {__expf(lC[4]), __expf(lC[5]), __expf(lC[6]), __expf(lC[7])};
            *(f32x4*)(ra.RG + (size_t)unit * 64 + ec) = g0; *(f32x4*)(ra.RG + (size_t)unit * 64 + ec + 4) = g1; }
        auto put = [&](int slot, const float* v) { u32x4 w; w.x = pk2(v[0], v[1]); w.y = pk2(v[2], v[3]); w.z = pk2(v[4], v[5]); w.w = pk2(v[6], v[7]); *(LAS u32x4*)(L + slot + et * IP + ec * 2) = w; };
        put(S_AT, at); put(S_BH, bh); put(S_KH, kh); put(S_RT, rt); put(S_KB, kb); put(S_BB, bb);
    }
    BAR();
    {
        const LAS unsigned char* Aimg = L + (grp ? S_RT : S_AT);
        f32x16 c1 = zero16(), c2 = zero16();
        if (!(tr == 0 && tc == 1)) {
#pragma unroll
            for (int s = 0; s < 4; ++s) { const bf16x8 af = rowfrag(Aimg, 32 * tr, 16 * s, r32, hi);
                c1 = MFMA32(af, rowfrag(L + S_BH, 32 * tc, 16 * s, r32, hi), c1); c2 = MFMA32(af, rowfrag(L + S_KH, 32 * tc, 16 * s, r32, hi), c2); }
        }
        const int ci = 32 * tc + r32;
#pragma unroll
        for (int i = 0; i < 16; ++i) { const int t = 32 * tr + (i & 3) + 8 * (i >> 2) + 4 * hi; const bool keep = grp ? (ci <= t) : (ci < t); if (!keep) { c1[i] = 0.f; c2[i] = 0.f; } }
        if (grp == 0) {
#pragma unroll
            for (int i = 0; i < 16; ++i) fAAB[(32 * tr + (i & 3) + 8 * (i >> 2) + 4 * hi) * 64 + ci] = c1[i];
            store_T(L + S_AAK, c2, 32 * tr, 32 * tc, r32, hi);
        } else { store_T(L + S_ARB, c1, 32 * tr, 32 * tc, r32, hi); store_T(L + S_ARK, c2, 32 * tr, 32 * tc, r32, hi); }
    }
    BAR();
    f32x16 nacc = zero16(), yacc = zero16();
    if (grp == 0) {
        const int bk = wave;
        float d[16];
        if (lane < 16) {
#pragma unroll
            for (int t = 0; t < 16; ++t) { float s = (t == lane) ? 1.f : 0.f;
#pragma unroll
                for (int i = 0; i < 16; ++i) if (i < t) s += fAAB[(16 * bk + t) * 64 + 16 * bk + i] * d[i];
                d[t] = s; }
        }
        if (lane < 16) {
            LAS unsigned char* rowp = L + S_TT + (16 * bk + lane) * IP;
#pragma unroll
            for (int cb = 0; cb < 4; ++cb) { u32x4 w0, w1;
                if (cb == bk) { w0.x = pk2(d[0], d[1]); w0.y = pk2(d[2], d[3]); w0.z = pk2(d[4], d[5]); w0.w = pk2(d[6], d[7]); w1.x = pk2(d[8], d[9]); w1.y = pk2(d[10], d[11]); w1.z = pk2(d[12], d[13]); w1.w = pk2(d[14], d[15]); }
                else { w0.x = w0.y = w0.z = w0.w = 0u; w1 = w0; }
                *(LAS u32x4*)(rowp + cb * 32) = w0; *(LAS u32x4*)(rowp + cb * 32 + 16) = w1; }
        }
    } else {
        f32x16 c = zero16();
#pragma unroll
        for (int s = 0; s < 4; ++s) c = MFMA32(colfrag(L + S_AAK, 32 * tr, 16 * s, lane), colfrag(L + S_V, 32 * tc, 16 * s, lane), c);
        store_T(L + S_W1, c, 32 * tr, 32 * tc, r32, hi);
    }
    BAR();
    if (grp == 0) {
        if (wave < 2) { const int p = 2 * wave;
            f32x16 x = MFMA32(rowfrag_f32(fAAB, 16 * (p + 1), 16 * p, r32, hi), rowfrag(L + S_TT, 16 * p, 16 * p, r32, hi), zero16());
            u32x4 xw; xw.x = pk2(x[0], x[1]); xw.y = pk2(x[2], x[3]); xw.z = pk2(x[4], x[5]); xw.w = pk2(x[6], x[7]);
            const f32x16 tb = MFMA32(colfrag_perm(L + S_TT, 16 * (p + 1), 16 * (p + 1), lane), __builtin_bit_cast(bf16x8, xw), zero16());
            if (r32 < 16) {
#pragma unroll
                for (int g = 0; g < 2; ++g) { u32x2 w; w.x = pk2(tb[4 * g], tb[4 * g + 1]); w.y = pk2(tb[4 * g + 2], tb[4 * g + 3]); *(LAS u32x2*)(L + S_TT + (16 * p + r32) * IP + (16 * (p + 1) + 8 * g + 4 * hi) * 2) = w; } }
        }
    } else {
#pragma unroll
        for (int s = 0; s < 4; ++s) { const bf16x8 vf = colfrag(L + S_V, 32 * tr, 16 * s, lane);
            nacc = MFMA32(vf, colfrag(L + S_KB, 32 * tc, 16 * s, lane), nacc); yacc = MFMA32(vf, colfrag(L + S_ARK, 32 * tc, 16 * s, lane), yacc); }
    }
    BAR();
    if (wave == 0) {
        f32x16 x = zero16();
#pragma unroll
        for (int s = 0; s < 2; ++s) x = MFMA32(rowfrag_f32(fAAB, 32, 16 * s, r32, hi), rowfrag(L + S_TT, 0, 16 * s, r32, hi), x);
        f32x16 tb = zero16();
#pragma unroll
        for (int s = 0; s < 2; ++s) { u32x4 xw; xw.x = pk2(x[8 * s], x[8 * s + 1]); xw.y = pk2(x[8 * s + 2], x[8 * s + 3]); xw.z = pk2(x[8 * s + 4], x[8 * s + 5]); xw.w = pk2(x[8 * s + 6], x[8 * s + 7]);
            tb = MFMA32(colfrag_perm(L + S_TT, 32, 32 + 16 * s, lane), __builtin_bit_cast(bf16x8, xw), tb); }
        store_T(L + S_TT, tb, 32, 0, r32, hi);
    }
    BAR();
    {
        f32x16 c = zero16();
#pragma unroll
        for (int s = 0; s < 4; ++s) { const bf16x8 tf = colfrag(L + S_TT, 32 * tr, 16 * s, lane);
            c = MFMA32(tf, grp ? rowfrag(L + S_W1, 32 * tc, 16 * s, r32, hi) : colfrag(L + S_AT, 32 * tc, 16 * s, lane), c); }
        store_T(L + (grp ? S_UV : S_AH), c, 32 * tr, 32 * tc, r32, hi);
    }
    BAR();
    {
        const LAS unsigned char* Aimg = L + (grp ? S_UV : S_AH);
        f32x16 c1 = grp ? nacc : zero16(), c2 = grp ? yacc : zero16();
#pragma unroll
        for (int s = 0; s < 4; ++s) { const bf16x8 af = rowfrag(Aimg, 32 * tr, 16 * s, r32, hi);
            c1 = MFMA32(af, colfrag(L + S_BB, 32 * tc, 16 * s, lane), c1); c2 = MFMA32(af, colfrag(L + S_ARB, 32 * tc, 16 * s, lane), c2); }
        GAS bf16_t* gq = (GAS bf16_t*)ra.RQ + (size_t)unit * 4096; GAS bf16_t* gm = (GAS bf16_t*)ra.RM + (size_t)unit * 4096; GAS bf16_t* gn = (GAS bf16_t*)ra.RN + (size_t)unit * 4096;
        if (grp == 0) {
            store_T_global(gm, c1, 32 * tr, 32 * tc, r32, hi);
#pragma unroll
            for (int g = 0; g < 4; ++g) { const u32x2 w = *(const LAS u32x2*)(L + S_RT + (32 * tc + r32) * IP + (32 * tr + 8 * g + 4 * hi) * 2);
                c2[4 * g] += bflo(w.x); c2[4 * g + 1] += bfhi(w.x); c2[4 * g + 2] += bflo(w.y); c2[4 * g + 3] += bfhi(w.y); }
            store_T_global(gq, c2, 32 * tr, 32 * tc, r32, hi);
        } else {
            store_T_global(gn, c1, 32 * tr, 32 * tc, r32, hi);
            GAS bf16_t* yp = (GAS bf16_t*)a.Y + (row0 + 32 * tc + r32) * DM + h * 64 + 32 * tr;
#pragma unroll
            for (int g = 0; g < 4; ++g) { u32x2 w; w.x = pk2(c2[4 * g], c2[4 * g + 1]); w.y = pk2(c2[4 * g + 2], c2[4 * g + 3]); *(GAS u32x2*)(yp + 8 * g + 4 * hi) = w; }
        }
    }
    BAR();
}

__device__ __forceinline__ void rwkv_scan_chain(const MixArgs& a, const RArgs& ra, unsigned char* ldsb, int b, int h) {
    const int tid = opaque_tid(), lane = tid & 63, wave = __builtin_amdgcn_readfirstlane(tid >> 6), r32 = lane & 31, hi = lane >> 5;
    LAS unsigned char* L = (LAS unsigned char*)ldsb;
    const int q = wave & 3, tr = q >> 1, tc = q & 1;
    f32x16 st = zero16();
    for (int i = tid; i < 2 * IMG / 16; i += 512) { u32x4 z; z.x = z.y = z.z = z.w = 0u; *(LAS u32x4*)(L + i * 16) = z; }
    BAR();
    const int ubase = (b * 6 + h) * 32;
    const size_t rowb = (size_t)b * SEQ;
#pragma unroll 1
    for (int ck = 0; ck < 32; ++ck) {
        const LAS unsigned char* Simg = L + (ck & 1) * IMG; LAS unsigned char* Snew = L + ((ck + 1) & 1) * IMG;
        const int unit = ubase + ck;
        if (wave < 4) {
            const GAS bf16_t* gm = (const GAS bf16_t*)ra.RM + (size_t)unit * 4096 + (32 * tc + r32) * 64 + 8 * hi;
            const GAS bf16_t* gn = (const GAS bf16_t*)ra.RN + (size_t)unit * 4096 + (32 * tc + r32) * 64 + 32 * tr + 4 * hi;
            bf16x8 bm[4];
#pragma unroll
            for (int s = 0; s < 4; ++s) bm[s] = *(const GAS bf16x8*)(gm + 16 * s);
            u32x2 nw[4];
#pragma unroll
            for (int g = 0; g < 4; ++g) nw[g] = *(const GAS u32x2*)(gn + 8 * g);
            const float gc = ra.RG[(size_t)unit * 64 + 32 * tc + r32];
            f32x16 acc;
#pragma unroll
            for (int g = 0; g < 4; ++g) { acc[4 * g] = st[4 * g] * gc + bflo(nw[g].x); acc[4 * g + 1] = st[4 * g + 1] * gc + bfhi(nw[g].x); acc[4 * g + 2] = st[4 * g + 2] * gc + bflo(nw[g].y); acc[4 * g + 3] = st[4 * g + 3] * gc + bfhi(nw[g].y); }
#pragma unroll
            for (int s = 0; s < 4; ++s) acc = MFMA32(colfrag(Simg, 32 * tr, 16 * s, lane), bm[s], acc);
            st = acc;
            store_T(Snew, st, 32 * tr, 32 * tc, r32, hi);
        } else if (wave < 6) {
            const int tw = wave - 4; const size_t trow = rowb + ck * 64 + 32 * tw + r32;
            const GAS bf16_t* gq = (const GAS bf16_t*)ra.RQ + (size_t)unit * 4096 + (32 * tw + r32) * 64 + 8 * hi;
            bf16x8 bq[4];
#pragma unroll
            for (int s = 0; s < 4; ++s) bq[s] = *(const GAS bf16x8*)(gq + 16 * s);
            GAS bf16_t* yp = (GAS bf16_t*)a.Y + trow * DM + h * 64;
            f32x16 y0, y1;
#pragma unroll
            for (int g = 0; g < 4; ++g) { const u32x2 w0 = *(const GAS u32x2*)(yp + 8 * g + 4 * hi), w1 = *(const GAS u32x2*)(yp + 32 + 8 * g + 4 * hi);
                y0[4 * g] = bflo(w0.x); y0[4 * g + 1] = bfhi(w0.x); y0[4 * g + 2] = bflo(w0.y); y0[4 * g + 3] = bfhi(w0.y);
                y1[4 * g] = bflo(w1.x); y1[4 * g + 1] = bfhi(w1.x); y1[4 * g + 2] = bflo(w1.y); y1[4 * g + 3] = bfhi(w1.y); }
#pragma unroll
            for (int s = 0; s < 4; ++s) { y0 = MFMA32(colfrag(Simg, 0, 16 * s, lane), bq[s], y0); y1 = MFMA32(colfrag(Simg, 32, 16 * s, lane), bq[s], y1); }
            float sm = 0.f;
#pragma unroll
            for (int i = 0; i < 16; ++i) sm += y0[i] + y1[i];
            sm += __shfl_xor(sm, 32); const float mean = sm * (1.f / 64.f);
            float sq = 0.f;
#pragma unroll
            for (int i = 0; i < 16; ++i) { const float d0 = y0[i] - mean, d1 = y1[i] - mean; sq += d0 * d0 + d1 * d1; }
            sq += __shfl_xor(sq, 32); const float rstd = 1.0f / sqrtf(sq * (1.f / 64.f) + GN_EPS);
            const float beta = ra.RB[trow * 8 + h];
            const GAS bf16_t* zr = (const GAS bf16_t*)a.Z + trow * ZP; const bool hp = (ck * 64 + 32 * tw + r32) > 0;
#pragma unroll
            for (int half = 0; half < 2; ++half)
#pragma unroll
                for (int g = 0; g < 4; ++g) {
                    const int v0 = 32 * half + 8 * g + 4 * hi, hc = h * 64 + v0;
                    const u32x2 vc = *(const GAS u32x2*)(zr + ZA_V + hc), gcw = *(const GAS u32x2*)(zr + ZA_G + hc);
                    u32x2 vp, gp; vp.x = vp.y = gp.x = gp.y = 0u; if (hp) { vp = *(const GAS u32x2*)(zr - ZP + ZA_V + hc); gp = *(const GAS u32x2*)(zr - ZP + ZA_G + hc); }
                    const f32x4 muv = *(const f32x4*)(ra.mu + ZA_V + hc), mug = *(const f32x4*)(ra.mu + ZA_G + hc), lg4 = *(const f32x4*)(ra.ln_g + hc), lb4 = *(const f32x4*)(ra.ln_b + hc);
                    const float vcur[4] = {bflo(vc.x), bfhi(vc.x), bflo(vc.y), bfhi(vc.y)}, vprv[4] = {bflo(vp.x), bfhi(vp.x), bflo(vp.y), bfhi(vp.y)};
                    const float gcur[4] = {bflo(gcw.x), bfhi(gcw.x), bflo(gcw.y), bfhi(gcw.y)}, gprv[4] = {bflo(gp.x), bfhi(gp.x), bflo(gp.y), bfhi(gp.y)};
                    float o[4];
#pragma unroll
                    for (int j = 0; j < 4; ++j) { const float vv = vcur[j] + (vprv[j] - vcur[j]) * muv[j], gg = gcur[j] + (gprv[j] - gcur[j]) * mug[j];
                        const float yv = half ? y1[4 * g + j] : y0[4 * g + j];
                        o[j] = ((yv - mean) * rstd * lg4[j] + lb4[j] + beta * vv) * gg * sigmoidf_(gg); }
                    u32x2 w; w.x = pk2(o[0], o[1]); w.y = pk2(o[2], o[3]); *(GAS u32x2*)(yp + v0) = w;
                }
        }
        BAR();
    }
}
}
constexpr int NWAVES = 8;
constexpr int RING_BYTES = 131072, LDSCTL_OFF = RING_BYTES, LDS_BYTES = 147456;
constexpr int CW_BAR = 4096;
struct Args { const float* in[19]; float* out; unsigned char* ws; };

__global__ void __launch_bounds__(NWAVES * 64, 2) mega_fwd(Args args) {
    extern __shared__ __attribute__((aligned(16))) unsigned char lds[];
    const int tid = threadIdx.x, lane = tid & 63, wave = __builtin_amdgcn_readfirstlane(tid >> 6);
    const int G = gridDim.x, bx = blockIdx.x;
    unsigned char* ws = args.ws;
    volatile LAS unsigned* MISC = (volatile LAS unsigned*)((LAS unsigned char*)lds + LDSCTL_OFF);
    for (int u = tid; u < (LDS_BYTES - LDSCTL_OFF) / 4; u += NWAVES * 64) ((LAS unsigned*)((LAS unsigned char*)lds + LDSCTL_OFF))[u] = 0u;
    __syncthreads();
    (void)xcd_barrier_post((unsigned*)(ws + WS_CTL) + CW_BAR, MISC + 8);
    volatile LAS unsigned long long* PTRS = (volatile LAS unsigned long long*)((LAS unsigned char*)lds + LDSCTL_OFF + 256);
    if (tid < 19) PTRS[tid] = (unsigned long long)(uintptr_t)args.in[tid];
    if (tid == 19) PTRS[19] = (unsigned long long)(uintptr_t)args.out;
    if (tid == 20) PTRS[20] = (unsigned long long)(uintptr_t)args.ws;
    __syncthreads();
#define ARGP(i) ((const float*)(uintptr_t)PTRS[i])
#define OUTP ((float*)(uintptr_t)PTRS[19])
#define WSP ((unsigned char*)(uintptr_t)PTRS[20])
#define GRID_BAR() do { XcdBarrier b_; b_.bar = (unsigned*)(WSP + WS_CTL) + CW_BAR; b_.x = xb_xcc_id(); b_.st = (volatile LAS unsigned*)((LAS unsigned char*)lds + LDSCTL_OFF) + 8; xcd_barrier(b_); } while (0)
    const int gw = bx * NWAVES + wave, ngw = G * NWAVES;
    int K1024 = DM, K256 = 256; asm volatile("" : "+s"(K1024), "+s"(K256));
    {
        const float* x = args.in[0]; bf16_t* bufA = (bf16_t*)(ws + WS_BUFA); float* ssqA = (float*)(ws + WS_SSQA);
        PrepArgs pa; pa.w_in = args.in[3]; pa.norm_g = args.in[2]; pa.w_out = args.in[14]; pa.ple_g = args.in[15]; pa.w_gate = args.in[16]; pa.w_proj = args.in[17]; pa.w_up = args.in[6]; pa.a_up = args.in[8]; pa.ws = ws;
        prep_tables(ws, bx * NWAVES * 64 + tid, G * NWAVES * 64);
        prep_weights(pa, gw, ngw, (LAS float*)((LAS unsigned char*)lds + wave * 16384), lane);
        for (int m = gw; m < MTOK; m += ngw) x_row_to_bf16(x + (size_t)m * DM, bufA + (size_t)m * DM, ssqA + (size_t)m * 16, lane);
    }
    GRID_BAR();
    for (int L = 0; L < DEPTH; ++L) {
#define PHASE_PTRS unsigned char* ws = WSP; bf16_t* cur = (bf16_t*)(ws + ((L & 1) ? WS_BUFB : WS_BUFA)); bf16_t* oth = (bf16_t*)(ws + ((L & 1) ? WS_BUFA : WS_BUFB)); const unsigned char* wl = ws + WS_W + (size_t)L * W_LAYER; \
        bf16_t* Z = (bf16_t*)(ws + WS_Z); float* PP = (float*)(ws + WS_Z); bf16_t* PB = (bf16_t*)(ws + WS_PB); float* ssqA = (float*)(ws + WS_SSQA); float* ssqB = (float*)(ws + WS_SSQB); float* out = OUTP; \
        (void)cur; (void)oth; (void)wl; (void)Z; (void)PP; (void)PB; (void)ssqA; (void)ssqB; (void)out;
        {
            PHASE_PTRS
            const float* tab16 = (const float*)(ws + WS_TAB16); const float* tabI = (const float*)(ws + WS_TABI);
            const float* src = ARGP(1) + (size_t)L * MTOK * 256; const int tid = opaque_tid();
            for (size_t i = (size_t)bx * 512 + tid; i < (size_t)MTOK * 256 / 8; i += (size_t)G * 512) {
                const f32x4 a = ((const f32x4*)src)[2 * i], b = ((const f32x4*)src)[2 * i + 1];
                u32x4 w; w.x = pk2(a.x, a.y); w.y = pk2(a.z, a.w); w.z = pk2(b.x, b.y); w.w = pk2(b.z, b.w); ((u32x4*)PB)[i] = w; }
            pg8::Gemm g{cur, (const bf16_t*)(wl + W_IN), MTOK, NPAD, K1024}; pg8::StaticOrder S; S.init(MTOK, NPAD, G, bx);
            epi::EpiInProj e; e.Z = Z; e.ssq = ssqA; e.tab16 = tab16; e.tabI = tabI;
            pg8::gemm_phase<epi::EpiInProj, pg8::StaticOrder, true, true>((PG8_LAS unsigned char*)lds, g, S, e);
        }
        GRID_BAR();
        {
            PHASE_PTRS
            MixArgs ma; ma.Z = Z; ma.Y = oth; ma.mu = ARGP(4) + L * 1664; ma.w0 = ARGP(5) + L * 384; ma.w_up = ARGP(6) + (size_t)L * 64 * 384; ma.a0 = ARGP(7) + L * 384; ma.a_up = ARGP(8) + (size_t)L * 64 * 384;
            ma.k_k = ARGP(9) + L * 384; ma.k_a = ARGP(10) + L * 384; ma.r_k = ARGP(11) + L * 384; ma.ln_g = ARGP(12) + L * 384; ma.ln_b = ARGP(13) + L * 384;
            rwkv::RArgs ra; ra.mu = ma.mu; ra.w0 = ma.w0; ra.a0 = ma.a0; ra.k_k = ma.k_k; ra.k_a = ma.k_a; ra.r_k = ma.r_k; ra.ln_g = ma.ln_g; ra.ln_b = ma.ln_b;
            ra.wupT = (const bf16_t*)(wl + W_WUPT); ra.aupT = (const bf16_t*)(wl + W_AUPT); ra.RQ = cur; ra.RM = cur + (size_t)3072 * 4096; ra.RN = (bf16_t*)(ws + WS_MISC + MISC_RN); ra.RG = (float*)(ws + WS_MISC + MISC_RG); ra.RB = (float*)(ws + WS_MISC + MISC_RB);
            for (int u = bx; u < 3072; u += G) rwkv::rwkv_chunk_unit(ma, ra, lds, u / 192, (u / 32) % 6, u & 31);
            for (int u = bx; u < 256; u += G) { dsa::dsa_unit(ma, lds, u >> 4, u & 15); dsa::dsa_unit(ma, lds, u >> 4, 31 - (u & 15)); }
            __syncthreads();
            float* LQ = (float*)(ws + WS_MISC);
            for (int u = bx; u < 768; u += G) dil::dil_unit(ma, LQ, lds, u / 48, (u % 48) >> 4, u & 15);
        }
        GRID_BAR();
        {
            PHASE_PTRS
            MixArgs ma; ma.Z = Z; ma.Y = oth; const float* LQ = (const float*)(ws + WS_MISC); const int lane = opaque_tid() & 63;
            rwkv::RArgs ra; ra.mu = ARGP(4) + L * 1664; ra.ln_g = ARGP(12) + L * 384; ra.ln_b = ARGP(13) + L * 384;
            ra.RQ = cur; ra.RM = cur + (size_t)3072 * 4096; ra.RN = (bf16_t*)(ws + WS_MISC + MISC_RN); ra.RG = (float*)(ws + WS_MISC + MISC_RG); ra.RB = (float*)(ws + WS_MISC + MISC_RB);
            for (int u = bx; u < 96; u += G) rwkv::rwkv_scan_chain(ma, ra, lds, u / 6, u % 6);
            for (int m = gw; m < MTOK; m += ngw) dil::dil_merge_row(ma, LQ, (size_t)m, lane);
        }
        GRID_BAR();
        {
            PHASE_PTRS
            const float* x = ARGP(0);
            pg8::Gemm g{oth, (const bf16_t*)(wl + W_OUT), MTOK, DM, K1024}; pg8::StaticOrder S; S.init(MTOK, DM, G, bx);
            epi::EpiOutProj e; e.xin = (L == 0) ? x : out; e.xout = out; e.xb = cur; e.ssq_out = ssqB;
            pg8::gemm_phase<epi::EpiOutProj, pg8::StaticOrder, true, true>((PG8_LAS unsigned char*)lds, g, S, e);
            pg8::Gemm g2{PB, (const bf16_t*)(wl + W_PROJ), MTOK, DM, K256};
            epi::EpiF32 e2; e2.C = PP;
            pg8::gemm_phase<epi::EpiF32, pg8::StaticOrder, true, true>((PG8_LAS unsigned char*)lds, g2, S, e2);
        }
        GRID_BAR();
        {
            PHASE_PTRS
            pg8::Gemm g{cur, (const bf16_t*)(wl + W_GATE), MTOK, DM, K1024}; pg8::StaticOrder S; S.init(MTOK, DM, G, bx);
            epi::EpiGate e; e.xio = out; e.pp = PP; e.xb = oth; e.ssq_in = ssqB; e.ssq_out = ssqA;
            pg8::gemm_phase<epi::EpiGate, pg8::StaticOrder, true, true>((PG8_LAS unsigned char*)lds, g, S, e);
        }
        GRID_BAR();
    }
    {
        const int L = 0; PHASE_PTRS
        const float* fg = ARGP(18); const int lane = opaque_tid() & 63;
        for (int m = gw; m < MTOK; m += ngw) { const float rs = row_rstd(ssqA + (size_t)m * 16); f32x4* xr = (f32x4*)(out + (size_t)m * DM) + lane;
#pragma unroll
            for (int j = 0; j < 4; ++j) { const f32x4 gv = ((const f32x4*)fg)[64 * j + lane]; xr[64 * j] = xr[64 * j] * rs * gv; } }
    }
}

extern "C" void kernel_launch(void* const* d_in, const int* in_sizes, int n_in, void* d_out, int out_size, void* d_ws, size_t ws_size, hipStream_t stream) {
    static int grid = 0;
    if (grid == 0) {
        if (n_in != 19 || out_size != MTOK * DM || ws_size < WS_END) { fprintf(stderr, "kernel_launch: unexpected shapes n_in %d out %d ws %zu\n", n_in, out_size, ws_size); grid = -1; return; }
        int dev = 0, cus = 0, per_cu = 0;
        if (hipGetDevice(&dev) != hipSuccess || hipDeviceGetAttribute(&cus, hipDeviceAttributeMultiprocessorCount, dev) != hipSuccess) { grid = -1; return; }
        if (hipFuncSetAttribute((const void*)mega_fwd, hipFuncAttributeMaxDynamicSharedMemorySize, LDS_BYTES) != hipSuccess) { fprintf(stderr, "kernel_launch: hipFuncSetAttribute failed\n"); grid = -1; return; }
        if (hipOccupancyMaxActiveBlocksPerMultiprocessor(&per_cu, (const void*)mega_fwd, NWAVES * 64, LDS_BYTES) != hipSuccess || per_cu < 1) { fprintf(stderr, "kernel_launch: occupancy query says %d blocks per CU\n", per_cu); (void)hipGetLastError(); grid = -1; return; }
        grid = cus;
    }
    if (grid < 0) return;
    if (hipMemsetAsync((char*)d_ws + WS_CTL, 0, 1 * MiB, stream) != hipSuccess) return;
    Args a; memset(&a, 0, sizeof a);
    for (int i = 0; i < 19; ++i) a.in[i] = (const float*)d_in[i];
    a.out = (float*)d_out; a.ws = (unsigned char*)d_ws;
    hipLaunchKernelGGL(mega_fwd, dim3(grid), dim3(NWAVES * 64), LDS_BYTES, stream, a);
}
```

Before: 6.311 ms.

## Rework DSA indexer top-k, split RWKV output phase, and use fast intrinsics

```diff
diff --git a/kernel.hip b/kernel.hip
--- a/kernel.hip
+++ b/kernel.hip
@@ -25,11 +25,14 @@
 typedef unsigned u32x2 __attribute__((ext_vector_type(2)));
 
 __device__ __forceinline__ unsigned f2bf(float f) { unsigned u = __builtin_bit_cast(unsigned, f); return (u + 0x7fffu + ((u >> 16) & 1u)) >> 16; }
-__device__ __forceinline__ unsigned pk2(float lo, float hi) { return f2bf(lo) | (f2bf(hi) << 16); }
+typedef float f32x2_t __attribute__((ext_vector_type(2))); typedef __bf16 bf16x2_t __attribute__((ext_vector_type(2)));
+__device__ __forceinline__ unsigned pk2(float lo, float hi) { const f32x2_t v = {lo, hi}; return __builtin_bit_cast(unsigned, __builtin_convertvector(v, bf16x2_t)); }
 __device__ __forceinline__ float bf2f(unsigned short b) { return __builtin_bit_cast(float, (unsigned)b << 16); }
 __device__ __forceinline__ float bflo(unsigned w) { return __builtin_bit_cast(float, w << 16); }
 __device__ __forceinline__ float bfhi(unsigned w) { return __builtin_bit_cast(float, w & 0xffff0000u); }
-__device__ __forceinline__ float sigmoidf_(float x) { return 1.0f / (1.0f + __expf(-x)); }
+__device__ __forceinline__ float sigmoidf_(float x) { return __builtin_amdgcn_rcpf(1.0f + __builtin_amdgcn_exp2f(-1.4426950408889634f * x)); }
+__device__ __forceinline__ float fexp_(float x) { return __builtin_amdgcn_exp2f(1.4426950408889634f * x); }
+__device__ __forceinline__ float tanhf_(float x) { const float e = __builtin_amdgcn_exp2f(fminf(2.8853900817779268f * x, 60.f)); return 1.0f - 2.0f * __builtin_amdgcn_rcpf(e + 1.0f); }
 __device__ __forceinline__ int opaque_tid() { int t = threadIdx.x; asm volatile("" : "+v"(t)); return t; }
 __device__ __forceinline__ float wave_sum(float v) {
 #pragma unroll
@@ -57,7 +60,7 @@
 constexpr size_t WS_Z_END = WS_Z + (size_t)MTOK * ZP * 2;
 constexpr size_t WS_MISC = 465 * MiB;
 constexpr size_t WS_END = 512 * MiB;
-constexpr size_t MISC_LQ = 0, MISC_RG = 1 * MiB, MISC_RN = 2 * MiB, MISC_RB = 26 * MiB;
+constexpr size_t MISC_LQ = 0, MISC_RG = 1 * MiB, MISC_RN = 2 * MiB, MISC_RB = 26 * MiB, MISC_KV = 27 * MiB, MISC_IKC = 35 * MiB;
 static_assert(W_AUPT + 48 * 1024 <= W_LAYER && WS_W + 4 * W_LAYER <= WS_BUFA && WS_Z_END <= WS_MISC, "ws map");
 namespace pg8 {
 #define PG8_LAS __attribute__((address_space(3)))
@@ -296,7 +299,7 @@
 __device__ __forceinline__ float row_rstd(const float* ssq_row) {
     const f32x4 a = *(const f32x4*)ssq_row, b = *(const f32x4*)(ssq_row + 4), c = *(const f32x4*)(ssq_row + 8), d = *(const f32x4*)(ssq_row + 12);
     const float s = ((a.x + a.y) + (a.z + a.w)) + ((b.x + b.y) + (b.z + b.w)) + ((c.x + c.y) + (c.z + c.w)) + ((d.x + d.y) + (d.z + d.w));
-    return 1.0f / sqrtf(s * (1.0f / DM) + NORM_EPS);
+    return __builtin_amdgcn_rsqf(s * (1.0f / DM) + NORM_EPS);
 }
 namespace epi {
 using pg8::Unit; using pg8::BM; using pg8::HALF;
@@ -310,7 +313,7 @@
 }
 struct EpiInProj {
     static constexpr bool PERM = true, AFTER_DRAIN = false;
-    bf16_t* Z; const float* ssq; const float* tab16; const float* tabI;
+    bf16_t* Z; const float* ssq; const float* tab16; const float* tabI; bf16_t* KV; bf16_t* IKC;
     __device__ __forceinline__ void operator()(const f32x4 (&acc)[2][2][4][2], const Unit& u, int wr, int wc, int fr, int fq) const {
         const int row0 = u.pm * BM + wr * 64 + fr;
         const int c00 = u.pn * BM + wc * 32 + 8 * fq, c01 = c00 + HALF;
@@ -337,10 +340,26 @@
                         a1[2] = v1[2] * c[3] - v1[3] * s[3]; a1[3] = v1[3] * c[3] + v1[2] * s[3];
                         v0 = a0; v1 = a1;
                     }
-                    *(u32x4*)(Z + (size_t)row * ZP + c0) = pack8(v0, v1);
+                    const u32x4 pk = pack8(v0, v1);
+                    if (c0 >= ZB_K && c0 < ZB_IQ) *(u32x4*)(KV + (size_t)row * 128 + (c0 - ZB_K)) = pk;
+                    else if (c0 >= ZB_IK && c0 < ZB_IW) *(u32x4*)(IKC + (size_t)row * 32 + (c0 - ZB_IK)) = pk;
+                    else *(u32x4*)(Z + (size_t)row * ZP + c0) = pk;
                 }
                 asm volatile("" ::: "memory");
             }
+    }
+};
+struct EpiPlainZ {
+    static constexpr bool PERM = true, AFTER_DRAIN = false;
+    bf16_t* Z;
+    __device__ __forceinline__ void operator()(const f32x4 (&acc)[2][2][4][2], const Unit& u, int wr, int wc, int fr, int fq) const {
+        const int row0 = u.pm * BM + wr * 64 + fr;
+#pragma unroll
+        for (int ai = 0; ai < 2; ++ai)
+#pragma unroll
+            for (int m = 0; m < 4; ++m)
+#pragma unroll
+                for (int bj = 0; bj < 2; ++bj) { const int c0 = u.pn * BM + bj * HALF + wc * 32 + 8 * fq; if (c0 < ZP) *(u32x4*)(Z + (size_t)(row0 + ai * HALF + m * 16) * ZP + c0) = pack8(acc[ai][bj][m][0], acc[ai][bj][m][1]); }
     }
 };
 struct EpiOutProj {
@@ -382,7 +401,7 @@
                     const size_t off = (size_t)row * DM + u.pn * BM + bj * HALF + wc * 32 + 8 * fq;
                     f32x4 g0 = acc[ai][bj][m][0] * rs, g1 = acc[ai][bj][m][1] * rs;
 #pragma unroll
-                    for (int i = 0; i < 4; ++i) { g0[i] = 1.0f / (1.0f + __expf(-g0[i])); g1[i] = 1.0f / (1.0f + __expf(-g1[i])); }
+                    for (int i = 0; i < 4; ++i) { g0[i] = sigmoidf_(g0[i]); g1[i] = sigmoidf_(g1[i]); }
                     const f32x4 x0 = *(const f32x4*)(xio + off) + g0 * *(const f32x4*)(pp + off), x1 = *(const f32x4*)(xio + off + 4) + g1 * *(const f32x4*)(pp + off + 4);
                     *(f32x4*)(xio + off) = x0; *(f32x4*)(xio + off + 4) = x1;
                     *(u32x4*)(xb + off) = pack8(x0, x1);
@@ -479,7 +498,7 @@
     }
     __syncthreads();
 }
-struct MixArgs { const bf16_t* Z; bf16_t* Y; const float* mu; const float* w0; const float* w_up; const float* a0; const float* a_up; const float* k_k; const float* k_a; const float* r_k; const float* ln_g; const float* ln_b; };
+struct MixArgs { const bf16_t* Z; bf16_t* Y; const bf16_t* KV; const bf16_t* IKC; const float* mu; const float* w0; const float* w_up; const float* a0; const float* a_up; const float* k_k; const float* k_a; const float* r_k; const float* ln_g; const float* ln_b; };
 
 __device__ __forceinline__ void rwkv_seq_phase(const MixArgs& a, unsigned char* ldsb, int chain  ) {
     constexpr int TB = 16;
@@ -669,17 +688,23 @@
 typedef short v4i16_t __attribute__((ext_vector_type(4)));
 typedef short s16x4 __attribute__((ext_vector_type(4)));
 constexpr int WAVE_LDS = 2048 + 4096;
+constexpr int IKS_OFF = 8 * WAVE_LDS, IKS_BYTES = 65536;
 __device__ __forceinline__ unsigned fkey(float f) { const unsigned b = __builtin_bit_cast(unsigned, f); return (b & 0x80000000u) ? ~b : (b | 0x80000000u); }
 __device__ __forceinline__ float keyf(unsigned u) { const unsigned b = (u & 0x80000000u) ? (u & 0x7fffffffu) : ~u; return __builtin_bit_cast(float, b); }
+__device__ __forceinline__ float relu_(float x) { const int b = __builtin_bit_cast(int, x); return __builtin_bit_cast(float, b > 0 ? b : 0); }
 __device__ __forceinline__ s16x4 vtr(const LAS unsigned char* p) { return __builtin_bit_cast(s16x4, __builtin_amdgcn_ds_read_tr16_b64_v4i16((LAS v4i16_t*)p)); }
 
-__device__ __forceinline__ unsigned next_pivot(unsigned ulo, unsigned uhi, int clo, int chi, int n, int it) {
+__device__ __forceinline__ unsigned next_pivot(unsigned ulo, unsigned uhi, int clo, int chi, int it) {
     unsigned p;
+    const bool hl = clo >= 0, hh = chi >= 0;
     if (it == 0) p = fkey(0.0f);
-    else if (chi == 0) { const float f = keyf(ulo); p = fkey(f >= 0.f ? 2.f * f + 0.25f : 0.5f * f + 0.125f); }
-    else if (clo == n) { const float f = keyf(uhi); p = fkey(f <= 0.f ? 2.f * f - 0.25f : 0.5f * f - 0.125f); }
-    else { float fr = ((float)(clo - 256) + 0.5f) / (float)(clo - chi); fr = fminf(fmaxf(fr, 1.f / 32.f), 31.f / 32.f); p = ulo + (unsigned)((float)(uhi - ulo) * fr); }
-    if ((it % 3 == 2 && clo != n && chi != 0) || !(p > ulo && p < uhi)) p = ulo + ((uhi - ulo) >> 1);
+    else if (!hh) { const float f = keyf(ulo); p = fkey(f >= 0.f ? 2.f * f + 0.25f : 0.5f * f + 0.125f); }
+    else if (!hl) { const float f = keyf(uhi); p = fkey(f <= 0.f ? 2.f * f - 0.25f : 0.5f * f - 0.125f); }
+    else { const float fl = keyf(ulo), fh = keyf(uhi);
+        float fr = ((float)(clo - 256) + 0.5f) * __builtin_amdgcn_rcpf((float)(clo - chi)); fr = fminf(fmaxf(fr, 1.f / 32.f), 31.f / 32.f);
+        if (it % 3 == 2) fr = 0.5f;
+        p = fkey(fl + (fh - fl) * fr); }
+    if (!(p > ulo && p < uhi)) p = ulo + ((uhi - ulo) >> 1);
     return p;
 }
 
@@ -693,8 +718,13 @@
     f32x16 zero16;
 #pragma unroll
     for (int i = 0; i < 16; ++i) zero16[i] = 0.f;
+#ifdef PROBE_SEL
+#define NRND 4
+#else
+#define NRND 2
+#endif
 #pragma unroll 1
-    for (int rnd = 0; rnd < 2; ++rnd) {
+    for (int rnd_ = 0; rnd_ < NRND; ++rnd_) { const int rnd = rnd_ & 1;
         const int tb = tw + 4 * rnd;
         const int qsub = 2 * ((r32 >> 2) & 1) + (r32 >> 4), head = (r32 & 3) + 4 * ((r32 >> 3) & 1);
         const GAS bf16_t* iqp = zb + (size_t)(tb + qsub) * ZP + ZB_IQ + head * 32 + 8 * hi;
@@ -708,40 +738,104 @@
         const int dA = tqA - 32 * ((tb + 3) >> 5);
         const int Tmax = (tb + 3) >> 5;
         int Tm_s = Tmax, Tm_b = Tmax; asm volatile("" : "+s"(Tm_s), "+s"(Tm_b));
-        const GAS bf16_t* kp = zb + (size_t)r32 * ZP + ZB_IK + 8 * hi;
-        bf16x8 kb0[2], kb1[2];
-#pragma unroll
-        for (int i = 0; i < 2; ++i) { if (i <= Tm_s) { kb0[i] = *(const GAS bf16x8*)kp; kb1[i] = *(const GAS bf16x8*)(kp + 16); } kp += 32 * ZP; asm volatile("" : "+v"(kp)); }
-#pragma unroll
-        for (int T = 0; T < 64; ++T) {
-            if (T <= Tm_s) {
-                f32x16 c = MFMA32(aiq0, kb0[T & 1], zero16); c = MFMA32(aiq1, kb1[T & 1], c);
-                if (T + 2 <= Tm_s) { kb0[T & 1] = *(const GAS bf16x8*)kp; kb1[T & 1] = *(const GAS bf16x8*)(kp + 16); }
-                kp += 32 * ZP; asm volatile("" : "+v"(kp) :: "memory");
-                float sA = 0.f, sB = 0.f;
-#pragma unroll
-                for (int r = 0; r < 8; ++r) { sA += wA[r] * fmaxf(c[r], 0.f); sB += wB[r] * fmaxf(c[8 + r], 0.f); }
-                const bool last = (T == Tm_s);
-                scA[T] = (!last || r32 <= dA) ? fkey(sA + 0.f) : 0u; scB[T] = (!last || r32 <= dA + 1) ? fkey(sB + 0.f) : 0u;
-            } else { scA[T] = 0u; scB[T] = 0u; }
+        const int TmaxU = 2 * blk + 1;
+        const int fsw = (r32 >> 2) & 3;
+        const LAS unsigned char* ikl = (const LAS unsigned char*)ldsb + IKS_OFF + r32 * 64;
+        const int off0 = (hi ^ fsw) * 16, off1 = ((2 + hi) ^ fsw) * 16;
+#ifdef PROBE_SCORE
+        for (int rep_ = 0; rep_ < 2; ++rep_)
+#endif
+#pragma unroll
+        for (int half = 0; half < 2; ++half) {
+            if (32 * half <= TmaxU) {
+                __syncthreads();
+                { const int nkeys = min(32 * (TmaxU + 1) - 1024 * half, 1024);
+                  const GAS bf16_t* src = (const GAS bf16_t*)a.IKC + ((size_t)b * SEQ + 1024 * half) * 32;
+                  for (int ch = tid; ch < nkeys * 4; ch += 512) { const int key = ch >> 2, c4 = ch & 3;
+                      *(LAS u32x4*)((LAS unsigned char*)ldsb + IKS_OFF + key * 64 + ((c4 ^ ((key >> 2) & 3)) * 16)) = *(const GAS u32x4*)(src + key * 32 + c4 * 8); } }
+                asm volatile("s_waitcnt vmcnt(0) lgkmcnt(0)" ::: "memory");
+                __syncthreads();
+                bf16x8 kb0[2], kb1[2];
+#pragma unroll
+                for (int i = 0; i < 2; ++i) { if (32 * half + i <= Tm_s) { kb0[i] = *(const LAS bf16x8*)(ikl + i * 2048 + off0); kb1[i] = *(const LAS bf16x8*)(ikl + i * 2048 + off1); } }
+#pragma unroll
+                for (int i = 0; i < 32; ++i) { const int T = 32 * half + i;
+                    if (T <= Tm_s) {
+                        f32x16 c = MFMA32(aiq0, kb0[i & 1], zero16); c = MFMA32(aiq1, kb1[i & 1], c);
+                        if (i + 2 < 32 && T + 2 <= Tm_s) { kb0[i & 1] = *(const LAS bf16x8*)(ikl + (i + 2) * 2048 + off0); kb1[i & 1] = *(const LAS bf16x8*)(ikl + (i + 2) * 2048 + off1); }
+                        float sA = 0.f, sB = 0.f;
+#pragma unroll
+                        for (int r = 0; r < 8; ++r) { sA += wA[r] * relu_(c[r]); sB += wB[r] * relu_(c[8 + r]); }
+                        const bool last = (T == Tm_s);
+                        scA[T] = (!last || r32 <= dA) ? fkey(sA + 0.f) : 0u; scB[T] = (!last || r32 <= dA + 1) ? fkey(sB + 0.f) : 0u;
+                    } else { scA[T] = 0u; scB[T] = 0u; }
+                }
+            } else {
+#pragma unroll
+                for (int i = 0; i < 32; ++i) { scA[32 * half + i] = 0u; scB[32 * half + i] = 0u; }
+            }
         }
         const int nA = tqA + 1, nB = tqB + 1;
-        unsigned uloA = 1u, uhiA = 0xffffffffu, uloB = 1u, uhiB = 0xffffffffu; int cloA = nA, chiA = 0, cloB = nB, chiB = 0;
+        unsigned uloA = 1u, uhiA = 0xffffffffu, uloB = 1u, uhiB = 0xffffffffu; int cloA = -1, chiA = -1, cloB = -1, chiB = -1;
         bool doneA = nA <= 256, doneB = nB <= 256;
         unsigned thA = 1u, thB = 1u; int needA = 0, needB = 0;
-        for (int it = 0; it < 200; ++it) {
-            if (!doneA && uhiA - uloA <= 1u) { thA = uhiA; needA = 256 - chiA; doneA = true; }
-            if (!doneB && uhiB - uloB <= 1u) { thB = uhiB; needB = 256 - chiB; doneB = true; }
-            if (!__any(!doneA || !doneB)) break;
-            const unsigned pA = doneA ? 0xffffffffu : next_pivot(uloA, uhiA, cloA, chiA, nA, it), pB = doneB ? 0xffffffffu : next_pivot(uloB, uhiB, cloB, chiB, nB, it);
+        int itn = 0;
+        for (; itn < 200; ++itn) {
+            if (!doneA && uhiA - uloA <= 1u) { thA = uhiA; needA = 256 - max(chiA, 0); doneA = true; }
+            if (!doneB && uhiB - uloB <= 1u) { thB = uhiB; needB = 256 - max(chiB, 0); doneB = true; }
+            const bool actA = !doneA && ((cloA < 0 ? nA : cloA) - max(chiA, 0) > 128), actB = !doneB && ((cloB < 0 ? nB : cloB) - max(chiB, 0) > 128);
+            if (!__any(actA || actB)) break;
+            const unsigned pA = actA ? next_pivot(uloA, uhiA, cloA, chiA, itn) : 0xffffffffu, pB = actB ? next_pivot(uloB, uhiB, cloB, chiB, itn) : 0xffffffffu;
             int ca = 0, cb = 0;
 #pragma unroll
-            for (int T = 0; T < 64; ++T) { ca += (scA[T] >= pA) ? 1 : 0; cb += (scB[T] >= pB) ? 1 : 0; }
+            for (int T = 0; T < 64; ++T)
+                asm("v_cmp_ge_u32 vcc, %2, %3\n\tv_addc_co_u32 %0, vcc, 0, %0, vcc\n\tv_cmp_ge_u32 vcc, %4, %5\n\tv_addc_co_u32 %1, vcc, 0, %1, vcc" : "+v"(ca), "+v"(cb) : "v"(scA[T]), "v"(pA), "v"(scB[T]), "v"(pB) : "vcc");
             int pk = ca | (cb << 16);
             pk += __shfl_xor(pk, 1); pk += __shfl_xor(pk, 2); pk += __shfl_xor(pk, 4); pk += __shfl_xor(pk, 8); pk += __shfl_xor(pk, 16);
             ca = pk & 0xffff; cb = pk >> 16;
-            if (!doneA) { if (ca == 256) { thA = pA; needA = 0; doneA = true; } else if (ca > 256) { uloA = pA; cloA = ca; } else { uhiA = pA; chiA = ca; } }
-            if (!doneB) { if (cb == 256) { thB = pB; needB = 0; doneB = true; } else if (cb > 256) { uloB = pB; cloB = cb; } else { uhiB = pB; chiB = cb; } }
+            if (actA) { if (ca == 256) { thA = pA; needA = 0; doneA = true; } else if (ca > 256) { uloA = pA; cloA = ca; } else { uhiA = pA; chiA = ca; } }
+            if (actB) { if (cb == 256) { thB = pB; needB = 0; doneB = true; } else if (cb > 256) { uloB = pB; cloB = cb; } else { uhiB = pB; chiB = cb; } }
+        }
+        if (__any(!doneA || !doneB)) {
+            LAS unsigned* lst = (LAS unsigned*)vimg;
+            LAS unsigned* lstA = lst + hi * 128, *lstB = lst + 256 + hi * 128;
+            const int trashA = 512 - hi * 128 + lane, trashB = 576 - 256 - hi * 128 + lane;
+            const unsigned wA_ = doneA ? 0u : uhiA - uloA, wB_ = doneB ? 0u : uhiB - uloB;
+            int posA = 0, posB = 0;
+#pragma unroll
+            for (int T = 0; T < 64; ++T) {
+                const bool fA = (scA[T] - uloA) < wA_, fB = (scB[T] - uloB) < wB_;
+                const unsigned long long mA = __ballot(fA), mB = __ballot(fB);
+                const int iA = hi ? __builtin_amdgcn_mbcnt_hi((unsigned)(mA >> 32), 0) : __builtin_amdgcn_mbcnt_lo((unsigned)mA, 0);
+                const int iB = hi ? __builtin_amdgcn_mbcnt_hi((unsigned)(mB >> 32), 0) : __builtin_amdgcn_mbcnt_lo((unsigned)mB, 0);
+                lstA[fA ? posA + iA : trashA] = scA[T];
+                lstB[fB ? posB + iB : trashB] = scB[T];
+                posA += hi ? __popc((unsigned)(mA >> 32)) : __popc((unsigned)mA); posB += hi ? __popc((unsigned)(mB >> 32)) : __popc((unsigned)mB);
+            }
+            asm volatile("s_waitcnt lgkmcnt(0)" ::: "memory");
+            unsigned ca_[4], cb_[4];
+#pragma unroll
+            for (int j = 0; j < 4; ++j) { ca_[j] = (r32 + 32 * j < posA) ? lstA[r32 + 32 * j] : 0u; cb_[j] = (r32 + 32 * j < posB) ? lstB[r32 + 32 * j] : 0u; }
+            const int baseA = max(chiA, 0), baseB = max(chiB, 0);
+            for (; itn < 400; ++itn) {
+                unsigned mnA = 0xffffffffu, mxA = 0u, mnB = 0xffffffffu, mxB = 0u;
+                const unsigned wa = doneA ? 0u : uhiA - uloA, wb = doneB ? 0u : uhiB - uloB;
+#pragma unroll
+                for (int j = 0; j < 4; ++j) { if ((ca_[j] - uloA) < wa) { mnA = min(mnA, ca_[j]); mxA = max(mxA, ca_[j]); } if ((cb_[j] - uloB) < wb) { mnB = min(mnB, cb_[j]); mxB = max(mxB, cb_[j]); } }
+#pragma unroll
+                for (int o = 1; o < 32; o <<= 1) { mnA = min(mnA, (unsigned)__shfl_xor((int)mnA, o)); mxA = max(mxA, (unsigned)__shfl_xor((int)mxA, o)); mnB = min(mnB, (unsigned)__shfl_xor((int)mnB, o)); mxB = max(mxB, (unsigned)__shfl_xor((int)mxB, o)); }
+                if (!doneA) { if (mnA >= mxA) { thA = mxA + 1u; needA = 256 - max(chiA, 0); doneA = true; } else { uloA = mnA; uhiA = mxA + 1u; if (cloA < 0) cloA = nA; if (chiA < 0) chiA = 0; } }
+                if (!doneB) { if (mnB >= mxB) { thB = mxB + 1u; needB = 256 - max(chiB, 0); doneB = true; } else { uloB = mnB; uhiB = mxB + 1u; if (cloB < 0) cloB = nB; if (chiB < 0) chiB = 0; } }
+                if (!__any(!doneA || !doneB)) break;
+                const unsigned pA = doneA ? 0xffffffffu : next_pivot(uloA, uhiA, cloA, chiA, itn | 1), pB = doneB ? 0xffffffffu : next_pivot(uloB, uhiB, cloB, chiB, itn | 1);
+                int pk = 0;
+#pragma unroll
+                for (int j = 0; j < 4; ++j) pk += ((ca_[j] >= pA) ? 1 : 0) + ((cb_[j] >= pB) ? 0x10000 : 0);
+                pk += __shfl_xor(pk, 1); pk += __shfl_xor(pk, 2); pk += __shfl_xor(pk, 4); pk += __shfl_xor(pk, 8); pk += __shfl_xor(pk, 16);
+                const int ca = baseA + (pk & 0xffff), cb = baseB + (pk >> 16);
+                if (!doneA) { if (ca == 256) { thA = pA; needA = 0; doneA = true; } else if (ca > 256) { uloA = pA; cloA = ca; } else { uhiA = pA; chiA = ca; } }
+                if (!doneB) { if (cb == 256) { thB = pB; needB = 0; doneB = true; } else if (cb > 256) { uloB = pB; cloB = cb; } else { uhiB = pB; chiB = cb; } }
+            }
         }
         int rem0 = __builtin_amdgcn_readlane(needA, 0), rem1 = __builtin_amdgcn_readlane(needB, 0), rem2 = __builtin_amdgcn_readlane(needA, 32), rem3 = __builtin_amdgcn_readlane(needB, 32);
         const bool anytie = (rem0 | rem1 | rem2 | rem3) != 0;
@@ -765,6 +859,7 @@
     }
     asm volatile("s_waitcnt lgkmcnt(0)" ::: "memory");
     const int qc = r32 >> 2, hc = r32 & 3;
+    const GAS bf16_t* kvb = (const GAS bf16_t*)a.KV + (size_t)b * SEQ * 128;
     const size_t qrow = (size_t)(b * SEQ + tw + qc);
     bf16x8 bq[4];
 #pragma unroll
@@ -777,10 +872,13 @@
     u32x4 vst[4]; bf16x8 ak[4];
     auto load_tile = [&](int T) {
 #pragma unroll
-        for (int s = 0; s < 4; ++s) ak[s] = *(const GAS bf16x8*)(zb + (size_t)(32 * T + r32) * ZP + ZB_K + 16 * s + 8 * hi);
-#pragma unroll
-        for (int i = 0; i < 4; ++i) vst[i] = *(const GAS u32x4*)(zb + (size_t)(32 * T + vwr_key + 8 * i) * ZP + ZB_V + 8 * vwr_ch);
+        for (int s = 0; s < 4; ++s) ak[s] = *(const GAS bf16x8*)(kvb + (size_t)(32 * T + r32) * 128 + 16 * s + 8 * hi);
+#pragma unroll
+        for (int i = 0; i < 4; ++i) vst[i] = *(const GAS u32x4*)(kvb + (size_t)(32 * T + vwr_key + 8 * i) * 128 + 64 + 8 * vwr_ch);
     };
+#ifdef PROBE_ATT
+    for (int rep_ = 0; rep_ < 2; ++rep_) { o0 = zero16; o1 = zero16; lsum = 0.f;
+#endif
     load_tile(0);
 #pragma unroll 1
     for (int T = 0; T <= Tend; ++T) {
@@ -814,6 +912,9 @@
             o0 = MFMA32(v0, pb, o0); o1 = MFMA32(v1, pb, o1);
         }
     }
+#ifdef PROBE_ATT
+    }
+#endif
     lsum += __shfl_xor(lsum, 32);
     const float rl = 1.0f / lsum;
     const GAS bf16_t* gp = (const GAS bf16_t*)a.Z + qrow * ZP + ZB_G + hc * 64; GAS bf16_t* yp = (GAS bf16_t*)a.Y + qrow * DM + 384 + hc * 64;
@@ -980,7 +1081,7 @@
         float v8[8], wd8[8], ad8[8];
         mix8(ZA_R + hc, r8); mix8(ZA_K + hc, k8); mix8(ZA_V + hc, v8); mix8(ZA_WD + ec, wd8); mix8(ZA_AD + ec, ad8);
 #pragma unroll
-        for (int i = 0; i < 8; ++i) wd8[i] = tanhf(wd8[i]);
+        for (int i = 0; i < 8; ++i) wd8[i] = tanhf_(wd8[i]);
         u32x4 w;
         w.x = pk2(wd8[0], wd8[1]); w.y = pk2(wd8[2], wd8[3]); w.z = pk2(wd8[4], wd8[5]); w.w = pk2(wd8[6], wd8[7]); *(LAS u32x4*)(L + S_WD + et * IP + ec * 2) = w;
         w.x = pk2(ad8[0], ad8[1]); w.y = pk2(ad8[2], ad8[3]); w.z = pk2(ad8[4], ad8[5]); w.w = pk2(ad8[6], ad8[7]); *(LAS u32x4*)(L + S_AD + et * IP + ec * 2) = w;
@@ -1031,16 +1132,16 @@
         }
         ss += __shfl_xor(ss, 1); ss += __shfl_xor(ss, 2); ss += __shfl_xor(ss, 4);
         bsum += __shfl_xor(bsum, 1); bsum += __shfl_xor(bsum, 2); bsum += __shfl_xor(bsum, 4);
-        const float rn = 1.0f / fmaxf(sqrtf(ss), 1e-12f);
+        const float rn = __builtin_amdgcn_rsqf(fmaxf(ss, 1e-24f));
         if ((tid & 7) == 0) ra.RB[(row0 + et) * 8 + h] = bsum;
         float at[8], bh[8], kh[8], rt[8], kb[8], bb[8];
 #pragma unroll
         for (int i = 0; i < 8; ++i) {
             const float kn = kk[i] * rn, bv = kn * eta[i];
-            const float ig = __expf(-lg[i]), gC = __expf(lC[i] - lg[i]);
-            at[i] = -kn * __expf(lp[i]); bh[i] = bv * ig; kh[i] = kp[i] * ig; rt[i] = r8[i] * __expf(lg[i]); kb[i] = kp[i] * gC; bb[i] = bv * gC;
-        }
-        if (et == 63) { f32x4 g0 = {__expf(lC[0]), __expf(lC[1]), __expf(lC[2]), __expf(lC[3])}, g1 = {__expf(lC[4]), __expf(lC[5]), __expf(lC[6]), __expf(lC[7])};
+            const float ig = fexp_(-lg[i]), gC = fexp_(lC[i] - lg[i]);
+            at[i] = -kn * fexp_(lp[i]); bh[i] = bv * ig; kh[i] = kp[i] * ig; rt[i] = r8[i] * fexp_(lg[i]); kb[i] = kp[i] * gC; bb[i] = bv * gC;
+        }
+        if (et == 63) { f32x4 g0 = {fexp_(lC[0]), fexp_(lC[1]), fexp_(lC[2]), fexp_(lC[3])}, g1 = {fexp_(lC[4]), fexp_(lC[5]), fexp_(lC[6]), fexp_(lC[7])};
             *(f32x4*)(ra.RG + (size_t)unit * 64 + ec) = g0; *(f32x4*)(ra.RG + (size_t)unit * 64 + ec + 4) = g1; }
         auto put = [&](int slot, const float* v) { u32x4 w; w.x = pk2(v[0], v[1]); w.y = pk2(v[2], v[3]); w.z = pk2(v[4], v[5]); w.w = pk2(v[6], v[7]); *(LAS u32x4*)(L + slot + et * IP + ec * 2) = w; };
         put(S_AT, at); put(S_BH, bh); put(S_KH, kh); put(S_RT, rt); put(S_KB, kb); put(S_BB, bb);
@@ -1102,7 +1203,8 @@
     } else {
 #pragma unroll
         for (int s = 0; s < 4; ++s) { const bf16x8 vf = colfrag(L + S_V, 32 * tr, 16 * s, lane);
-            nacc = MFMA32(vf, colfrag(L + S_KB, 32 * tc, 16 * s, lane), nacc); yacc = MFMA32(vf, colfrag(L + S_ARK, 32 * tc, 16 * s, lane), yacc); }
+            nacc = MFMA32(colfrag(L + S_KB, 32 * tr, 16 * s, lane), colfrag(L + S_V, 32 * tc, 16 * s, lane), nacc);
+            yacc = MFMA32(vf, colfrag(L + S_ARK, 32 * tc, 16 * s, lane), yacc); }
     }
     BAR();
     if (wave == 0) {
@@ -1129,7 +1231,9 @@
         f32x16 c1 = grp ? nacc : zero16(), c2 = grp ? yacc : zero16();
 #pragma unroll
         for (int s = 0; s < 4; ++s) { const bf16x8 af = rowfrag(Aimg, 32 * tr, 16 * s, r32, hi);
-            c1 = MFMA32(af, colfrag(L + S_BB, 32 * tc, 16 * s, lane), c1); c2 = MFMA32(af, colfrag(L + S_ARB, 32 * tc, 16 * s, lane), c2); }
+            if (grp) c1 = MFMA32(colfrag(L + S_BB, 32 * tr, 16 * s, lane), rowfrag(L + S_UV, 32 * tc, 16 * s, r32, hi), c1);
+            else c1 = MFMA32(af, colfrag(L + S_BB, 32 * tc, 16 * s, lane), c1);
+            c2 = MFMA32(af, colfrag(L + S_ARB, 32 * tc, 16 * s, lane), c2); }
         GAS bf16_t* gq = (GAS bf16_t*)ra.RQ + (size_t)unit * 4096; GAS bf16_t* gm = (GAS bf16_t*)ra.RM + (size_t)unit * 4096; GAS bf16_t* gn = (GAS bf16_t*)ra.RN + (size_t)unit * 4096;
         if (grp == 0) {
             store_T_global(gm, c1, 32 * tr, 32 * tc, r32, hi);
@@ -1147,7 +1251,7 @@
     BAR();
 }
 
-__device__ __forceinline__ void rwkv_scan_chain(const MixArgs& a, const RArgs& ra, unsigned char* ldsb, int b, int h) {
+template <bool DRY = false> __device__ __forceinline__ void rwkv_scan_chain(const RArgs& ra, unsigned char* ldsb, int b, int h) {
     const int tid = opaque_tid(), lane = tid & 63, wave = __builtin_amdgcn_readfirstlane(tid >> 6), r32 = lane & 31, hi = lane >> 5;
     LAS unsigned char* L = (LAS unsigned char*)ldsb;
     const int q = wave & 3, tr = q >> 1, tc = q & 1;
@@ -1155,72 +1259,109 @@
     for (int i = tid; i < 2 * IMG / 16; i += 512) { u32x4 z; z.x = z.y = z.z = z.w = 0u; *(LAS u32x4*)(L + i * 16) = z; }
     BAR();
     const int ubase = (b * 6 + h) * 32;
-    const size_t rowb = (size_t)b * SEQ;
+    bf16x8 bm[4]; u32x2 nw[4]; f32x4 gc[4];
+    auto fetch = [&](int unit) {
+        const GAS bf16_t* gm = (const GAS bf16_t*)ra.RM + (size_t)unit * 4096 + (32 * tr + r32) * 64 + 8 * hi;
+        const GAS bf16_t* gn = (const GAS bf16_t*)ra.RN + (size_t)unit * 4096 + (32 * tc + r32) * 64 + 32 * tr + 4 * hi;
+#pragma unroll
+        for (int s = 0; s < 4; ++s) bm[s] = *(const GAS bf16x8*)(gm + 16 * s);
+#pragma unroll
+        for (int g = 0; g < 4; ++g) { nw[g] = *(const GAS u32x2*)(gn + 8 * g); gc[g] = *(const GAS f32x4*)(ra.RG + (size_t)unit * 64 + 32 * tr + 8 * g + 4 * hi); }
+    };
+    if (wave < 4) fetch(ubase);
 #pragma unroll 1
     for (int ck = 0; ck < 32; ++ck) {
         const LAS unsigned char* Simg = L + (ck & 1) * IMG; LAS unsigned char* Snew = L + ((ck + 1) & 1) * IMG;
-        const int unit = ubase + ck;
         if (wave < 4) {
-            const GAS bf16_t* gm = (const GAS bf16_t*)ra.RM + (size_t)unit * 4096 + (32 * tc + r32) * 64 + 8 * hi;
-            const GAS bf16_t* gn = (const GAS bf16_t*)ra.RN + (size_t)unit * 4096 + (32 * tc + r32) * 64 + 32 * tr + 4 * hi;
-            bf16x8 bm[4];
-#pragma unroll
-            for (int s = 0; s < 4; ++s) bm[s] = *(const GAS bf16x8*)(gm + 16 * s);
-            u32x2 nw[4];
-#pragma unroll
-            for (int g = 0; g < 4; ++g) nw[g] = *(const GAS u32x2*)(gn + 8 * g);
-            const float gc = ra.RG[(size_t)unit * 64 + 32 * tc + r32];
+            const int unit = ubase + ck;
             f32x16 acc;
 #pragma unroll
-            for (int g = 0; g < 4; ++g) { acc[4 * g] = st[4 * g] * gc + bflo(nw[g].x); acc[4 * g + 1] = st[4 * g + 1] * gc + bfhi(nw[g].x); acc[4 * g + 2] = st[4 * g + 2] * gc + bflo(nw[g].y); acc[4 * g + 3] = st[4 * g + 3] * gc + bfhi(nw[g].y); }
-#pragma unroll
-            for (int s = 0; s < 4; ++s) acc = MFMA32(colfrag(Simg, 32 * tr, 16 * s, lane), bm[s], acc);
+            for (int g = 0; g < 4; ++g) { acc[4 * g] = st[4 * g] * gc[g][0] + bflo(nw[g].x); acc[4 * g + 1] = st[4 * g + 1] * gc[g][1] + bfhi(nw[g].x); acc[4 * g + 2] = st[4 * g + 2] * gc[g][2] + bflo(nw[g].y); acc[4 * g + 3] = st[4 * g + 3] * gc[g][3] + bfhi(nw[g].y); }
+#pragma unroll
+            for (int s = 0; s < 4; ++s) acc = MFMA32(bm[s], rowfrag(Simg, 32 * tc, 16 * s, r32, hi), acc);
+            asm volatile("s_waitcnt vmcnt(0)" ::: "memory");
+            __builtin_amdgcn_s_barrier();
+            if (!DRY || st[0] == 1.2345e-30f) store_T_global((GAS bf16_t*)ra.RM + (size_t)unit * 4096, st, 32 * tr, 32 * tc, r32, hi);
             st = acc;
             store_T(Snew, st, 32 * tr, 32 * tc, r32, hi);
-        } else if (wave < 6) {
-            const int tw = wave - 4; const size_t trow = rowb + ck * 64 + 32 * tw + r32;
-            const GAS bf16_t* gq = (const GAS bf16_t*)ra.RQ + (size_t)unit * 4096 + (32 * tw + r32) * 64 + 8 * hi;
-            bf16x8 bq[4];
-#pragma unroll
-            for (int s = 0; s < 4; ++s) bq[s] = *(const GAS bf16x8*)(gq + 16 * s);
-            GAS bf16_t* yp = (GAS bf16_t*)a.Y + trow * DM + h * 64;
-            f32x16 y0, y1;
-#pragma unroll
-            for (int g = 0; g < 4; ++g) { const u32x2 w0 = *(const GAS u32x2*)(yp + 8 * g + 4 * hi), w1 = *(const GAS u32x2*)(yp + 32 + 8 * g + 4 * hi);
-                y0[4 * g] = bflo(w0.x); y0[4 * g + 1] = bfhi(w0.x); y0[4 * g + 2] = bflo(w0.y); y0[4 * g + 3] = bfhi(w0.y);
-                y1[4 * g] = bflo(w1.x); y1[4 * g + 1] = bfhi(w1.x); y1[4 * g + 2] = bflo(w1.y); y1[4 * g + 3] = bfhi(w1.y); }
-#pragma unroll
-            for (int s = 0; s < 4; ++s) { y0 = MFMA32(colfrag(Simg, 0, 16 * s, lane), bq[s], y0); y1 = MFMA32(colfrag(Simg, 32, 16 * s, lane), bq[s], y1); }
-            float sm = 0.f;
-#pragma unroll
-            for (int i = 0; i < 16; ++i) sm += y0[i] + y1[i];
-            sm += __shfl_xor(sm, 32); const float mean = sm * (1.f / 64.f);
-            float sq = 0.f;
-#pragma unroll
-            for (int i = 0; i < 16; ++i) { const float d0 = y0[i] - mean, d1 = y1[i] - mean; sq += d0 * d0 + d1 * d1; }
-            sq += __shfl_xor(sq, 32); const float rstd = 1.0f / sqrtf(sq * (1.f / 64.f) + GN_EPS);
-            const float beta = ra.RB[trow * 8 + h];
-            const GAS bf16_t* zr = (const GAS bf16_t*)a.Z + trow * ZP; const bool hp = (ck * 64 + 32 * tw + r32) > 0;
-#pragma unroll
-            for (int half = 0; half < 2; ++half)
-#pragma unroll
-                for (int g = 0; g < 4; ++g) {
-                    const int v0 = 32 * half + 8 * g + 4 * hi, hc = h * 64 + v0;
-                    const u32x2 vc = *(const GAS u32x2*)(zr + ZA_V + hc), gcw = *(const GAS u32x2*)(zr + ZA_G + hc);
-                    u32x2 vp, gp; vp.x = vp.y = gp.x = gp.y = 0u; if (hp) { vp = *(const GAS u32x2*)(zr - ZP + ZA_V + hc); gp = *(const GAS u32x2*)(zr - ZP + ZA_G + hc); }
-                    const f32x4 muv = *(const f32x4*)(ra.mu + ZA_V + hc), mug = *(const f32x4*)(ra.mu + ZA_G + hc), lg4 = *(const f32x4*)(ra.ln_g + hc), lb4 = *(const f32x4*)(ra.ln_b + hc);
-                    const float vcur[4] = {bflo(vc.x), bfhi(vc.x), bflo(vc.y), bfhi(vc.y)}, vprv[4] = {bflo(vp.x), bfhi(vp.x), bflo(vp.y), bfhi(vp.y)};
-                    const float gcur[4] = {bflo(gcw.x), bfhi(gcw.x), bflo(gcw.y), bfhi(gcw.y)}, gprv[4] = {bflo(gp.x), bfhi(gp.x), bflo(gp.y), bfhi(gp.y)};
-                    float o[4];
-#pragma unroll
-                    for (int j = 0; j < 4; ++j) { const float vv = vcur[j] + (vprv[j] - vcur[j]) * muv[j], gg = gcur[j] + (gprv[j] - gcur[j]) * mug[j];
-                        const float yv = half ? y1[4 * g + j] : y0[4 * g + j];
-                        o[j] = ((yv - mean) * rstd * lg4[j] + lb4[j] + beta * vv) * gg * sigmoidf_(gg); }
-                    u32x2 w; w.x = pk2(o[0], o[1]); w.y = pk2(o[2], o[3]); *(GAS u32x2*)(yp + v0) = w;
-                }
+            if (ck < 31) fetch(unit + 1);
+        } else {
+            asm volatile("s_waitcnt vmcnt(0)" ::: "memory");
+            __builtin_amdgcn_s_barrier();
         }
         BAR();
     }
+}
+constexpr int RP = 136, RTILE = 64 * RP, R3_TEAM_LDS = 3 * RTILE;
+__device__ __forceinline__ void rwkv_out_unit(const MixArgs& a, const RArgs& ra, unsigned char* ldsb, int b, int h, int ck) {
+    const int tid = opaque_tid(), lane = tid & 63, wave = __builtin_amdgcn_readfirstlane(tid >> 6), r32 = lane & 31, hi = lane >> 5;
+    const int tw = wave & 1, tt = tid & 127;
+    LAS unsigned char* TL = (LAS unsigned char*)ldsb + (wave >> 1) * R3_TEAM_LDS;
+    LAS unsigned char* VM = TL, *SG = TL + RTILE, *YC = TL + 2 * RTILE;
+    const int unit = (b * 6 + h) * 32 + ck;
+    const size_t row0 = (size_t)b * SEQ + ck * 64;
+#pragma unroll
+    for (int j = 0; j < 4; ++j) {
+        const int c = tt + 128 * j, t = c >> 3, c8 = (c & 7) * 8, hc = h * 64 + c8;
+        const GAS bf16_t* zr = (const GAS bf16_t*)a.Z + (row0 + t) * ZP; const bool hp = (ck * 64 + t) > 0;
+        const u32x4 vc = *(const GAS u32x4*)(zr + ZA_V + hc), gcw = *(const GAS u32x4*)(zr + ZA_G + hc);
+        u32x4 vp, gp; vp.x = vp.y = vp.z = vp.w = 0u; gp = vp; if (hp) { vp = *(const GAS u32x4*)(zr - ZP + ZA_V + hc); gp = *(const GAS u32x4*)(zr - ZP + ZA_G + hc); }
+        const u32x4 yc = *(const GAS u32x4*)((const GAS bf16_t*)a.Y + (row0 + t) * DM + hc);
+        const f32x4 mv0 = *(const f32x4*)(ra.mu + ZA_V + hc), mv1 = *(const f32x4*)(ra.mu + ZA_V + hc + 4), mg0 = *(const f32x4*)(ra.mu + ZA_G + hc), mg1 = *(const f32x4*)(ra.mu + ZA_G + hc + 4);
+        const float vcur[8] = {bflo(vc.x), bfhi(vc.x), bflo(vc.y), bfhi(vc.y), bflo(vc.z), bfhi(vc.z), bflo(vc.w), bfhi(vc.w)}, vprv[8] = {bflo(vp.x), bfhi(vp.x), bflo(vp.y), bfhi(vp.y), bflo(vp.z), bfhi(vp.z), bflo(vp.w), bfhi(vp.w)};
+        const float gcur[8] = {bflo(gcw.x), bfhi(gcw.x), bflo(gcw.y), bfhi(gcw.y), bflo(gcw.z), bfhi(gcw.z), bflo(gcw.w), bfhi(gcw.w)}, gprv[8] = {bflo(gp.x), bfhi(gp.x), bflo(gp.y), bfhi(gp.y), bflo(gp.z), bfhi(gp.z), bflo(gp.w), bfhi(gp.w)};
+        const float muv[8] = {mv0[0], mv0[1], mv0[2], mv0[3], mv1[0], mv1[1], mv1[2], mv1[3]}, mug[8] = {mg0[0], mg0[1], mg0[2], mg0[3], mg1[0], mg1[1], mg1[2], mg1[3]};
+        float vm[8], sg[8];
+#pragma unroll
+        for (int i = 0; i < 8; ++i) { vm[i] = vcur[i] + (vprv[i] - vcur[i]) * muv[i]; const float gg = gcur[i] + (gprv[i] - gcur[i]) * mug[i]; sg[i] = gg * sigmoidf_(gg); }
+        u32x4 w; w.x = pk2(vm[0], vm[1]); w.y = pk2(vm[2], vm[3]); w.z = pk2(vm[4], vm[5]); w.w = pk2(vm[6], vm[7]);
+        *(LAS u32x2*)(VM + t * RP + c8 * 2) = (u32x2){w.x, w.y}; *(LAS u32x2*)(VM + t * RP + c8 * 2 + 8) = (u32x2){w.z, w.w};
+        w.x = pk2(sg[0], sg[1]); w.y = pk2(sg[2], sg[3]); w.z = pk2(sg[4], sg[5]); w.w = pk2(sg[6], sg[7]);
+        *(LAS u32x2*)(SG + t * RP + c8 * 2) = (u32x2){w.x, w.y}; *(LAS u32x2*)(SG + t * RP + c8 * 2 + 8) = (u32x2){w.z, w.w};
+        *(LAS u32x2*)(YC + t * RP + c8 * 2) = (u32x2){yc.x, yc.y}; *(LAS u32x2*)(YC + t * RP + c8 * 2 + 8) = (u32x2){yc.z, yc.w};
+    }
+    const GAS bf16_t* gq = (const GAS bf16_t*)ra.RQ + (size_t)unit * 4096 + (32 * tw + r32) * 64 + 8 * hi;
+    const GAS bf16_t* gs = (const GAS bf16_t*)ra.RM + (size_t)unit * 4096 + r32 * 64 + 8 * hi;
+    bf16x8 bq[4], a0[4], a1[4];
+#pragma unroll
+    for (int s = 0; s < 4; ++s) { bq[s] = *(const GAS bf16x8*)(gq + 16 * s); a0[s] = *(const GAS bf16x8*)(gs + 16 * s); a1[s] = *(const GAS bf16x8*)(gs + 32 * 64 + 16 * s); }
+    const float beta = ra.RB[(row0 + 32 * tw + r32) * 8 + h];
+    BAR();
+    const int tl = 32 * tw + r32;
+    f32x16 y0, y1;
+#pragma unroll
+    for (int g = 0; g < 4; ++g) { const u32x2 w0 = *(const LAS u32x2*)(YC + tl * RP + (8 * g + 4 * hi) * 2), w1 = *(const LAS u32x2*)(YC + tl * RP + (32 + 8 * g + 4 * hi) * 2);
+        y0[4 * g] = bflo(w0.x); y0[4 * g + 1] = bfhi(w0.x); y0[4 * g + 2] = bflo(w0.y); y0[4 * g + 3] = bfhi(w0.y);
+        y1[4 * g] = bflo(w1.x); y1[4 * g + 1] = bfhi(w1.x); y1[4 * g + 2] = bflo(w1.y); y1[4 * g + 3] = bfhi(w1.y); }
+#pragma unroll
+    for (int s = 0; s < 4; ++s) { y0 = MFMA32(a0[s], bq[s], y0); y1 = MFMA32(a1[s], bq[s], y1); }
+    float sm = 0.f;
+#pragma unroll
+    for (int i = 0; i < 16; ++i) sm += y0[i] + y1[i];
+    sm += __shfl_xor(sm, 32); const float mean = sm * (1.f / 64.f);
+    float sq = 0.f;
+#pragma unroll
+    for (int i = 0; i < 16; ++i) { const float d0 = y0[i] - mean, d1 = y1[i] - mean; sq += d0 * d0 + d1 * d1; }
+    sq += __shfl_xor(sq, 32); const float rstd = __builtin_amdgcn_rsqf(sq * (1.f / 64.f) + GN_EPS);
+#pragma unroll
+    for (int half = 0; half < 2; ++half)
+#pragma unroll
+        for (int g = 0; g < 4; ++g) {
+            const int v0 = 32 * half + 8 * g + 4 * hi, hc = h * 64 + v0;
+            const u32x2 vw = *(const LAS u32x2*)(VM + tl * RP + v0 * 2), sw = *(const LAS u32x2*)(SG + tl * RP + v0 * 2);
+            const f32x4 lg4 = *(const f32x4*)(ra.ln_g + hc), lb4 = *(const f32x4*)(ra.ln_b + hc);
+            const float vv[4] = {bflo(vw.x), bfhi(vw.x), bflo(vw.y), bfhi(vw.y)}, ss[4] = {bflo(sw.x), bfhi(sw.x), bflo(sw.y), bfhi(sw.y)};
+            float o[4];
+#pragma unroll
+            for (int j = 0; j < 4; ++j) { const float yv = half ? y1[4 * g + j] : y0[4 * g + j]; o[j] = ((yv - mean) * rstd * lg4[j] + lb4[j] + beta * vv[j]) * ss[j]; }
+            u32x2 w; w.x = pk2(o[0], o[1]); w.y = pk2(o[2], o[3]); *(LAS u32x2*)(YC + tl * RP + v0 * 2) = w;
+        }
+    BAR();
+#pragma unroll
+    for (int j = 0; j < 4; ++j) { const int c = tt + 128 * j, t = c >> 3, c8 = (c & 7) * 8;
+        const u32x2 lo = *(const LAS u32x2*)(YC + t * RP + c8 * 2), hi2 = *(const LAS u32x2*)(YC + t * RP + c8 * 2 + 8);
+        u32x4 w; w.x = lo.x; w.y = lo.y; w.z = hi2.x; w.w = hi2.y; *(GAS u32x4*)((GAS bf16_t*)a.Y + (row0 + t) * DM + h * 64 + c8) = w; }
+    BAR();
 }
 }
 constexpr int NWAVES = 8;
@@ -1228,6 +1369,7 @@
 constexpr int CW_BAR = 4096;
 struct Args { const float* in[19]; float* out; unsigned char* ws; };
 
+__device__ __forceinline__ unsigned long long rd_ptr_u(volatile LAS unsigned long long* p) { const unsigned long long v = *p; const unsigned lo = __builtin_amdgcn_readfirstlane((unsigned)v), hi = __builtin_amdgcn_readfirstlane((unsigned)(v >> 32)); return ((unsigned long long)hi << 32) | lo; }
 __global__ void __launch_bounds__(NWAVES * 64, 2) mega_fwd(Args args) {
     extern __shared__ __attribute__((aligned(16))) unsigned char lds[];
     const int tid = threadIdx.x, lane = tid & 63, wave = __builtin_amdgcn_readfirstlane(tid >> 6);
@@ -1242,17 +1384,28 @@
     if (tid == 19) PTRS[19] = (unsigned long long)(uintptr_t)args.out;
     if (tid == 20) PTRS[20] = (unsigned long long)(uintptr_t)args.ws;
     __syncthreads();
-#define ARGP(i) ((const float*)(uintptr_t)PTRS[i])
-#define OUTP ((float*)(uintptr_t)PTRS[19])
-#define WSP ((unsigned char*)(uintptr_t)PTRS[20])
-#define GRID_BAR() do { XcdBarrier b_; b_.bar = (unsigned*)(WSP + WS_CTL) + CW_BAR; b_.x = xb_xcc_id(); b_.st = (volatile LAS unsigned*)((LAS unsigned char*)lds + LDSCTL_OFF) + 8; xcd_barrier(b_); } while (0)
-    const int gw = bx * NWAVES + wave, ngw = G * NWAVES;
+#define PTRS_RD(i) rd_ptr_u(({ LAS unsigned long long* p_ = (LAS unsigned long long*)((LAS unsigned char*)lds + LDSCTL_OFF + 256); asm volatile("" : "+v"(p_)); (volatile LAS unsigned long long*)p_ + (i); }))
+#define ARGP(i) ((const float*)(uintptr_t)PTRS_RD(i))
+#define OUTP ((float*)(uintptr_t)PTRS_RD(19))
+#define WSP ((unsigned char*)(uintptr_t)PTRS_RD(20))
+#ifdef PROBE_BAR
+#define GRID_BAR() do { GRID_BAR1(); GRID_BAR1(); } while (0)
+#else
+#define GRID_BAR() GRID_BAR1()
+#endif
+#define GRID_BAR1() do { XcdBarrier b_; b_.bar = (unsigned*)(WSP + WS_CTL) + CW_BAR; b_.x = xb_xcc_id(); b_.st = (volatile LAS unsigned*)((LAS unsigned char*)lds + LDSCTL_OFF) + 8; xcd_barrier(b_); } while (0)
+#define PHASE_IDS const int tid = opaque_tid(), lane = tid & 63, wave = __builtin_amdgcn_readfirstlane(tid >> 6), gw = bx * NWAVES + wave, ngw = G * NWAVES; (void)lane; (void)gw; (void)ngw; (void)tid; (void)wave;
     int K1024 = DM, K256 = 256; asm volatile("" : "+s"(K1024), "+s"(K256));
     {
+        PHASE_IDS
         const float* x = args.in[0]; bf16_t* bufA = (bf16_t*)(ws + WS_BUFA); float* ssqA = (float*)(ws + WS_SSQA);
         PrepArgs pa; pa.w_in = args.in[3]; pa.norm_g = args.in[2]; pa.w_out = args.in[14]; pa.ple_g = args.in[15]; pa.w_gate = args.in[16]; pa.w_proj = args.in[17]; pa.w_up = args.in[6]; pa.a_up = args.in[8]; pa.ws = ws;
         prep_tables(ws, bx * NWAVES * 64 + tid, G * NWAVES * 64);
         prep_weights(pa, gw, ngw, (LAS float*)((LAS unsigned char*)lds + wave * 16384), lane);
+#ifdef PROBE_PRO
+        prep_weights(pa, gw, ngw, (LAS float*)((LAS unsigned char*)lds + wave * 16384), lane);
+        for (int m = gw; m < MTOK; m += ngw) x_row_to_bf16(x + (size_t)m * DM, bufA + (size_t)m * DM, ssqA + (size_t)m * 16, lane);
+#endif
         for (int m = gw; m < MTOK; m += ngw) x_row_to_bf16(x + (size_t)m * DM, bufA + (size_t)m * DM, ssqA + (size_t)m * 16, lane);
     }
     GRID_BAR();
@@ -1263,35 +1416,63 @@
         {
             PHASE_PTRS
             const float* tab16 = (const float*)(ws + WS_TAB16); const float* tabI = (const float*)(ws + WS_TABI);
-            const float* src = ARGP(1) + (size_t)L * MTOK * 256; const int tid = opaque_tid();
+            const float* src = ARGP(1) + (size_t)L * MTOK * 256; PHASE_IDS
             for (size_t i = (size_t)bx * 512 + tid; i < (size_t)MTOK * 256 / 8; i += (size_t)G * 512) {
                 const f32x4 a = ((const f32x4*)src)[2 * i], b = ((const f32x4*)src)[2 * i + 1];
                 u32x4 w; w.x = pk2(a.x, a.y); w.y = pk2(a.z, a.w); w.z = pk2(b.x, b.y); w.w = pk2(b.z, b.w); ((u32x4*)PB)[i] = w; }
             pg8::Gemm g{cur, (const bf16_t*)(wl + W_IN), MTOK, NPAD, K1024}; pg8::StaticOrder S; S.init(MTOK, NPAD, G, bx);
-            epi::EpiInProj e; e.Z = Z; e.ssq = ssqA; e.tab16 = tab16; e.tabI = tabI;
+            epi::EpiInProj e; e.Z = Z; e.ssq = ssqA; e.tab16 = tab16; e.tabI = tabI; e.KV = (bf16_t*)(ws + WS_MISC + MISC_KV); e.IKC = (bf16_t*)(ws + WS_MISC + MISC_IKC);
+#ifdef PROBE_G1
+            pg8::gemm_phase<epi::EpiInProj, pg8::StaticOrder, true, true>((PG8_LAS unsigned char*)lds, g, S, e);
+#endif
+#ifdef PROBE_G1P
+            { epi::EpiPlainZ ep; ep.Z = Z; pg8::gemm_phase<epi::EpiPlainZ, pg8::StaticOrder, true, true>((PG8_LAS unsigned char*)lds, g, S, ep); }
+#endif
             pg8::gemm_phase<epi::EpiInProj, pg8::StaticOrder, true, true>((PG8_LAS unsigned char*)lds, g, S, e);
         }
         GRID_BAR();
         {
             PHASE_PTRS
-            MixArgs ma; ma.Z = Z; ma.Y = oth; ma.mu = ARGP(4) + L * 1664; ma.w0 = ARGP(5) + L * 384; ma.w_up = ARGP(6) + (size_t)L * 64 * 384; ma.a0 = ARGP(7) + L * 384; ma.a_up = ARGP(8) + (size_t)L * 64 * 384;
+            MixArgs ma; ma.Z = Z; ma.Y = oth; ma.KV = (const bf16_t*)(ws + WS_MISC + MISC_KV); ma.IKC = (const bf16_t*)(ws + WS_MISC + MISC_IKC); ma.mu = ARGP(4) + L * 1664; ma.w0 = ARGP(5) + L * 384; ma.w_up = ARGP(6) + (size_t)L * 64 * 384; ma.a0 = ARGP(7) + L * 384; ma.a_up = ARGP(8) + (size_t)L * 64 * 384;
             ma.k_k = ARGP(9) + L * 384; ma.k_a = ARGP(10) + L * 384; ma.r_k = ARGP(11) + L * 384; ma.ln_g = ARGP(12) + L * 384; ma.ln_b = ARGP(13) + L * 384;
             rwkv::RArgs ra; ra.mu = ma.mu; ra.w0 = ma.w0; ra.a0 = ma.a0; ra.k_k = ma.k_k; ra.k_a = ma.k_a; ra.r_k = ma.r_k; ra.ln_g = ma.ln_g; ra.ln_b = ma.ln_b;
             ra.wupT = (const bf16_t*)(wl + W_WUPT); ra.aupT = (const bf16_t*)(wl + W_AUPT); ra.RQ = cur; ra.RM = cur + (size_t)3072 * 4096; ra.RN = (bf16_t*)(ws + WS_MISC + MISC_RN); ra.RG = (float*)(ws + WS_MISC + MISC_RG); ra.RB = (float*)(ws + WS_MISC + MISC_RB);
+#ifdef PROBE_R1
+            for (int rep = 0; rep < 2; ++rep)
+#endif
             for (int u = bx; u < 3072; u += G) rwkv::rwkv_chunk_unit(ma, ra, lds, u / 192, (u / 32) % 6, u & 31);
-            for (int u = bx; u < 256; u += G) { dsa::dsa_unit(ma, lds, u >> 4, u & 15); dsa::dsa_unit(ma, lds, u >> 4, 31 - (u & 15)); }
+            for (int u = bx; u < 256; u += G) { const int bb = (u & 7) * 2 + ((u >> 3) & 1), jj = u >> 4; dsa::dsa_unit(ma, lds, bb, jj); dsa::dsa_unit(ma, lds, bb, 31 - jj); }
             __syncthreads();
             float* LQ = (float*)(ws + WS_MISC);
+#ifdef PROBE_DIL
+            for (int rep = 0; rep < 2; ++rep)
+#endif
             for (int u = bx; u < 768; u += G) dil::dil_unit(ma, LQ, lds, u / 48, (u % 48) >> 4, u & 15);
         }
         GRID_BAR();
         {
             PHASE_PTRS
-            MixArgs ma; ma.Z = Z; ma.Y = oth; const float* LQ = (const float*)(ws + WS_MISC); const int lane = opaque_tid() & 63;
+            MixArgs ma; ma.Z = Z; ma.Y = oth; const float* LQ = (const float*)(ws + WS_MISC); PHASE_IDS
             rwkv::RArgs ra; ra.mu = ARGP(4) + L * 1664; ra.ln_g = ARGP(12) + L * 384; ra.ln_b = ARGP(13) + L * 384;
             ra.RQ = cur; ra.RM = cur + (size_t)3072 * 4096; ra.RN = (bf16_t*)(ws + WS_MISC + MISC_RN); ra.RG = (float*)(ws + WS_MISC + MISC_RG); ra.RB = (float*)(ws + WS_MISC + MISC_RB);
-            for (int u = bx; u < 96; u += G) rwkv::rwkv_scan_chain(ma, ra, lds, u / 6, u % 6);
-            for (int m = gw; m < MTOK; m += ngw) dil::dil_merge_row(ma, LQ, (size_t)m, lane);
+            if (G > 96) {
+#ifdef PROBE_R2
+                if (bx < 96) rwkv::rwkv_scan_chain<true>(ra, lds, bx / 6, bx % 6);
+#endif
+                if (bx < 96) rwkv::rwkv_scan_chain(ra, lds, bx / 6, bx % 6);
+                else for (int m = (bx - 96) * NWAVES + wave; m < MTOK; m += (G - 96) * NWAVES) dil::dil_merge_row(ma, LQ, (size_t)m, lane);
+            } else {
+                for (int u = bx; u < 96; u += G) rwkv::rwkv_scan_chain(ra, lds, u / 6, u % 6);
+                for (int m = gw; m < MTOK; m += ngw) dil::dil_merge_row(ma, LQ, (size_t)m, lane);
+            }
+        }
+        GRID_BAR();
+        {
+            PHASE_PTRS
+            MixArgs ma; ma.Z = Z; ma.Y = oth;
+            rwkv::RArgs ra; ra.mu = ARGP(4) + L * 1664; ra.ln_g = ARGP(12) + L * 384; ra.ln_b = ARGP(13) + L * 384;
+            ra.RQ = cur; ra.RM = cur + (size_t)3072 * 4096; ra.RB = (float*)(ws + WS_MISC + MISC_RB); PHASE_IDS
+            for (int u4 = bx; u4 < 768; u4 += G) { const int u = u4 * 4 + (wave >> 1); rwkv::rwkv_out_unit(ma, ra, lds, u / 192, (u / 32) % 6, u & 31); }
         }
         GRID_BAR();
         {
@@ -1303,6 +1484,12 @@
             pg8::Gemm g2{PB, (const bf16_t*)(wl + W_PROJ), MTOK, DM, K256};
             epi::EpiF32 e2; e2.C = PP;
             pg8::gemm_phase<epi::EpiF32, pg8::StaticOrder, true, true>((PG8_LAS unsigned char*)lds, g2, S, e2);
+#ifdef PROBE_PP
+            pg8::gemm_phase<epi::EpiF32, pg8::StaticOrder, true, true>((PG8_LAS unsigned char*)lds, g2, S, e2);
+#endif
+#ifdef PROBE_G2
+            { epi::EpiF32 e3; e3.C = (float*)(ws + WS_BUFA)  ; e3.C = PP; pg8::gemm_phase<epi::EpiF32, pg8::StaticOrder, true, true>((PG8_LAS unsigned char*)lds, g, S, e3); pg8::gemm_phase<epi::EpiF32, pg8::StaticOrder, true, true>((PG8_LAS unsigned char*)lds, g2, S, e2); }
+#endif
         }
         GRID_BAR();
         {
@@ -1315,7 +1502,7 @@
     }
     {
         const int L = 0; PHASE_PTRS
-        const float* fg = ARGP(18); const int lane = opaque_tid() & 63;
+        const float* fg = ARGP(18); PHASE_IDS
         for (int m = gw; m < MTOK; m += ngw) { const float rs = row_rstd(ssqA + (size_t)m * 16); f32x4* xr = (f32x4*)(out + (size_t)m * DM) + lane;
 #pragma unroll
             for (int j = 0; j < 4; ++j) { const f32x4 gv = ((const f32x4*)fg)[64 * j + lane]; xr[64 * j] = xr[64 * j] * rs * gv; } }
```

Result: faster. 5.056 ms (-19.9%).
